# Optimization experiments

Hardware: AMD Instinct MI355X
Metric: run time of the kernel (lower is better)

Reference implementation:

```python
"""One inference step (DEPTH layers) of a hybrid decoder with Hymba-style parallel head groups.

Each layer: RMSNorm -> one combined input projection whose columns are split into
  [q (16 heads x 64) | k (4 kv heads x 64) | v (4 x 64) | conv GLU value (1024) | conv GLU gate (1024)];
  head group A: sliding-window (128) grouped-query attention with learned per-head sinks and
  partial rotary (first 16 of 64 dims, theta 500000), evaluated in banded 128-query blocks;
  head group B: Conformer convolution module (GLU -> causal depthwise conv width 31 -> LayerNorm over
  channels -> swish), whose closing pointwise projection is its rows of the shared output projection;
  concat(group A, group B) -> one output projection -> residual add;
  RMSNorm -> squared-ReLU MLP (4*D_MODEL) -> residual add.  Final RMSNorm.

Inputs:
  x_prompt   (BATCH, SEQ, D_MODEL)        positions 0..SEQ-1
  x_sample   (DEC_BATCH, DEC_SEQ, D_MODEL) positions PAST_LEN..PAST_LEN+DEC_SEQ-1
  cache_k    (DEPTH, DEC_BATCH, min(WINDOW, PAST_LEN), N_KV_HEADS, HEAD_DIM)  rotated keys of the last window positions
  cache_v    (DEPTH, DEC_BATCH, min(WINDOW, PAST_LEN), N_KV_HEADS, HEAD_DIM)
  cache_conv (DEPTH, DEC_BATCH, CONV_W-1, CONV_CH)   last GLU outputs (depthwise conv inputs)
  followed by the weights (leading DEPTH axis).
Output tuple:
  (y_prompt (BATCH, SEQ, D_MODEL),
   y_sample (DEC_BATCH, DEC_SEQ, D_MODEL),
   prompt_k (DEPTH, BATCH, WINDOW, N_KV_HEADS, HEAD_DIM), prompt_v (same),
   prompt_conv (DEPTH, BATCH, CONV_W-1, CONV_CH),
   sample_k (DEPTH, DEC_BATCH, min(WINDOW, PAST_LEN), N_KV_HEADS, HEAD_DIM), sample_v (same),
   sample_conv (DEPTH, DEC_BATCH, CONV_W-1, CONV_CH))
The sample buffers are the updated window / convolution buffers (old rows shifted out, new rows appended).
"""
import jax
import jax.numpy as jnp
from jax import lax

D_MODEL = 2048
BATCH = 16
SEQ = 2048
DEPTH = 1
DEC_BATCH = 128
DEC_SEQ = 1
PAST_LEN = 16384

HEAD_DIM = 64
N_HEADS = 16
N_KV_HEADS = 4
GROUP = N_HEADS // N_KV_HEADS
WINDOW = 128
BLOCK = WINDOW
ROT_DIM = HEAD_DIM // 4
ROPE_THETA = 500000.0
ATTN_SCALE = HEAD_DIM ** -0.5
Q_DIM = N_HEADS * HEAD_DIM
KV_DIM = N_KV_HEADS * HEAD_DIM
CONV_CH = D_MODEL - Q_DIM
CONV_W = 31
MIX_WIDTH = Q_DIM + CONV_CH
IN_DIM = Q_DIM + 2 * KV_DIM + 2 * CONV_CH
D_FF = 4 * D_MODEL
EPS = 1e-5


def _rms_norm(x, g):
    xf = x.astype(jnp.float32)
    y = xf * lax.rsqrt(jnp.mean(xf * xf, axis=-1, keepdims=True) + EPS)
    return (y * g.astype(jnp.float32)).astype(x.dtype)


def _partial_rope(x, pos):
    half = ROT_DIM // 2
    inv_freq = jnp.power(jnp.float32(ROPE_THETA), -jnp.arange(half, dtype=jnp.float32) * 2.0 / ROT_DIM)
    ang = pos.astype(jnp.float32)[:, None] * inv_freq[None, :]
    cos = jnp.cos(ang)[None, :, None, :]
    sin = jnp.sin(ang)[None, :, None, :]
    xr = x[..., :ROT_DIM].astype(jnp.float32)
    x1, x2 = xr[..., :half], xr[..., half:]
    rot = jnp.concatenate([x1 * cos - x2 * sin, x2 * cos + x1 * sin], axis=-1).astype(x.dtype)
    return jnp.concatenate([rot, x[..., ROT_DIM:]], axis=-1)


def _project_in(hn, w_in, b_in, pos):
    n, t, _ = hn.shape
    z = hn @ w_in + b_in
    o1, o2, o3, o4 = Q_DIM, Q_DIM + KV_DIM, Q_DIM + 2 * KV_DIM, Q_DIM + 2 * KV_DIM + CONV_CH
    q = z[..., :o1].reshape(n, t, N_HEADS, HEAD_DIM)
    k = z[..., o1:o2].reshape(n, t, N_KV_HEADS, HEAD_DIM)
    v = z[..., o2:o3].reshape(n, t, N_KV_HEADS, HEAD_DIM)
    u = z[..., o3:o4] * jax.nn.sigmoid(z[..., o4:])
    return _partial_rope(q, pos), _partial_rope(k, pos), v, u


def _sink_softmax(s, mask, sink):
    s = jnp.where(mask, s, -jnp.inf)
    m = jnp.maximum(jnp.max(s, axis=-1, keepdims=True), sink)
    p = jnp.exp(s - m)
    return p / (jnp.sum(p, axis=-1, keepdims=True) + jnp.exp(sink - m))


def _banded_window_attention(q, k, v, sinks):
    n, t = q.shape[:2]
    nb = t // BLOCK
    qb = q.reshape(n, nb, BLOCK, N_KV_HEADS, GROUP, HEAD_DIM)
    kb = k.reshape(n, nb, BLOCK, N_KV_HEADS, HEAD_DIM)
    vb = v.reshape(n, nb, BLOCK, N_KV_HEADS, HEAD_DIM)

    def with_prev(xb):
        prev = jnp.concatenate([jnp.zeros_like(xb[:, :1]), xb[:, :-1]], axis=1)
        return jnp.concatenate([prev, xb], axis=2)

    kk, vv = with_prev(kb), with_prev(vb)
    s = jnp.einsum('bnqhgd,bnshd->bnhgqs', qb, kk, preferred_element_type=jnp.float32) * ATTN_SCALE
    i = jnp.arange(BLOCK)[:, None]
    j = jnp.arange(2 * BLOCK)[None, :]
    rel = i + BLOCK - j
    band = (rel >= 0) & (rel < WINDOW)
    has_prev = (jnp.arange(nb) > 0)[:, None, None] | (j >= BLOCK)[None]
    mask = (band[None] & has_prev)[None, :, None, None]
    sink = sinks.astype(jnp.float32).reshape(1, 1, N_KV_HEADS, GROUP, 1, 1)
    p = _sink_softmax(s, mask, sink)
    o = jnp.einsum('bnhgqs,bnshd->bnqhgd', p.astype(v.dtype), vv)
    return o.reshape(n, t, Q_DIM)


def _window_cache_attention(q, k, v, buf_k, buf_v, sinks):
    n, t = q.shape[:2]
    wb = buf_k.shape[1]
    kk = jnp.concatenate([buf_k.astype(k.dtype), k], axis=1)
    vv = jnp.concatenate([buf_v.astype(v.dtype), v], axis=1)
    qg = q.reshape(n, t, N_KV_HEADS, GROUP, HEAD_DIM)
    s = jnp.einsum('bqhgd,bshd->bhgqs', qg, kk, preferred_element_type=jnp.float32) * ATTN_SCALE
    q_pos = PAST_LEN + jnp.arange(t)
    k_pos = PAST_LEN - wb + jnp.arange(wb + t)
    rel = q_pos[:, None] - k_pos[None, :]
    mask = ((rel >= 0) & (rel < WINDOW))[None, None, None]
    sink = sinks.astype(jnp.float32).reshape(1, N_KV_HEADS, GROUP, 1, 1)
    p = _sink_softmax(s, mask, sink)
    o = jnp.einsum('bhgqs,bshd->bqhgd', p.astype(vv.dtype), vv)
    return o.reshape(n, t, Q_DIM), kk[:, -wb:], vv[:, -wb:]


def _conv_branch(u_ext, conv_w, conv_b, ln_g, ln_b):
    y = lax.conv_general_dilated(
        u_ext, conv_w[:, None, :].astype(u_ext.dtype), window_strides=(1,), padding='VALID',
        dimension_numbers=('NWC', 'WIO', 'NWC'), feature_group_count=u_ext.shape[-1])
    y = (y + conv_b).astype(jnp.float32)
    mu = jnp.mean(y, axis=-1, keepdims=True)
    yc = y - mu
    var = jnp.mean(yc * yc, axis=-1, keepdims=True)
    yn = yc * lax.rsqrt(var + EPS) * ln_g.astype(jnp.float32) + ln_b.astype(jnp.float32)
    return (yn * jax.nn.sigmoid(yn)).astype(u_ext.dtype)


def _merge_and_mlp(h, attn_o, conv_o, w_out, b_out, norm2_g, w_up, w_down):
    h = h + jnp.concatenate([attn_o, conv_o], axis=-1) @ w_out + b_out
    hn = _rms_norm(h, norm2_g)
    return h + jnp.square(jax.nn.relu(hn @ w_up)) @ w_down


def setup_inputs(seed: int = 0) -> dict:
    key = jax.random.key(seed)
    ks = jax.random.split(key, 20)
    f32 = jnp.float32
    wb = min(WINDOW, PAST_LEN)
    nrm = lambda k, shape, scale: jax.random.normal(k, shape, f32) * scale
    return {
        'x_prompt': nrm(ks[0], (BATCH, SEQ, D_MODEL), 1.0),
        'x_sample': nrm(ks[1], (DEC_BATCH, DEC_SEQ, D_MODEL), 1.0),
        'cache_k': nrm(ks[2], (DEPTH, DEC_BATCH, wb, N_KV_HEADS, HEAD_DIM), 1.0),
        'cache_v': nrm(ks[3], (DEPTH, DEC_BATCH, wb, N_KV_HEADS, HEAD_DIM), 1.0),
        'cache_conv': nrm(ks[4], (DEPTH, DEC_BATCH, CONV_W - 1, CONV_CH), 0.5),
        'norm1_g': 1.0 + nrm(ks[5], (DEPTH, D_MODEL), 0.02),
        'w_in': nrm(ks[6], (DEPTH, D_MODEL, IN_DIM), D_MODEL ** -0.5),
        'b_in': nrm(ks[7], (DEPTH, IN_DIM), 0.02),
        'attn_sinks': nrm(ks[8], (DEPTH, N_HEADS), 0.5),
        'conv_w': nrm(ks[9], (DEPTH, CONV_W, CONV_CH), CONV_W ** -0.5),
        'conv_b': nrm(ks[10], (DEPTH, CONV_CH), 0.02),
        'conv_ln_g': 1.0 + nrm(ks[11], (DEPTH, CONV_CH), 0.02),
        'conv_ln_b': nrm(ks[12], (DEPTH, CONV_CH), 0.02),
        'w_out': nrm(ks[13], (DEPTH, MIX_WIDTH, D_MODEL), MIX_WIDTH ** -0.5),
        'b_out': nrm(ks[14], (DEPTH, D_MODEL), 0.02),
        'norm2_g': 1.0 + nrm(ks[15], (DEPTH, D_MODEL), 0.02),
        'w_up': nrm(ks[16], (DEPTH, D_MODEL, D_FF), D_MODEL ** -0.5),
        'w_down': nrm(ks[17], (DEPTH, D_FF, D_MODEL), D_FF ** -0.5),
        'final_norm_g': 1.0 + nrm(ks[18], (D_MODEL,), 0.02),
    }


def reference(x_prompt, x_sample, cache_k, cache_v, cache_conv, norm1_g, w_in, b_in, attn_sinks,
              conv_w, conv_b, conv_ln_g, conv_ln_b, w_out, b_out, norm2_g, w_up, w_down, final_norm_g):
    t_p = x_prompt.shape[1]
    t_s = x_sample.shape[1]
    pos_p = jnp.arange(t_p, dtype=jnp.int32)
    pos_s = PAST_LEN + jnp.arange(t_s, dtype=jnp.int32)
    wp = min(WINDOW, t_p)
    hp, hs = x_prompt, x_sample
    pk, pv, pc, sk, sv, sc = [], [], [], [], [], []
    for l in range(DEPTH):
        q, k, v, u = _project_in(_rms_norm(hp, norm1_g[l]), w_in[l], b_in[l], pos_p)
        a_o = _banded_window_attention(q, k, v, attn_sinks[l])
        c_o = _conv_branch(jnp.pad(u, ((0, 0), (CONV_W - 1, 0), (0, 0))),
                           conv_w[l], conv_b[l], conv_ln_g[l], conv_ln_b[l])
        hp = _merge_and_mlp(hp, a_o, c_o, w_out[l], b_out[l], norm2_g[l], w_up[l], w_down[l])
        pk.append(k[:, -wp:])
        pv.append(v[:, -wp:])
        pc.append(u[:, -(CONV_W - 1):])
        q, k, v, u = _project_in(_rms_norm(hs, norm1_g[l]), w_in[l], b_in[l], pos_s)
        a_o, nk, nv = _window_cache_attention(q, k, v, cache_k[l], cache_v[l], attn_sinks[l])
        u_ext = jnp.concatenate([cache_conv[l].astype(u.dtype), u], axis=1)
        c_o = _conv_branch(u_ext, conv_w[l], conv_b[l], conv_ln_g[l], conv_ln_b[l])
        hs = _merge_and_mlp(hs, a_o, c_o, w_out[l], b_out[l], norm2_g[l], w_up[l], w_down[l])
        sk.append(nk)
        sv.append(nv)
        sc.append(u_ext[:, -(CONV_W - 1):])
    y_prompt = _rms_norm(hp, final_norm_g)
    y_sample = _rms_norm(hs, final_norm_g)
    return (y_prompt, y_sample, jnp.stack(pk), jnp.stack(pv), jnp.stack(pc),
            jnp.stack(sk), jnp.stack(sv), jnp.stack(sc))
```

## Files before the change

### kernel.hip

```cpp
#include <hip/hip_runtime.h>
#include <hip/hip_cooperative_groups.h>
#include <cstdio>
#include <cstdint>
namespace cg = cooperative_groups;

#ifndef MK_LAUNCHES
#define MK_LAUNCHES 1
#endif

constexpr int DM = 2048, NBATCH = 16, SEQ = 2048, MP = NBATCH * SEQ, MS = 128, MR = MP + MS, RPAD = 33024;
constexpr int QD = 1024, KVD = 256, CCH = 1024, IN_DIM = 3584, DFF = 8192, CONVW = 31;
constexpr float EPS = 1e-5f;
constexpr float C2 = 0.125f * 1.4426950408889634f;
constexpr float LOG2E = 1.4426950408889634f;
constexpr size_t O_Y = 0, O_PK = 67371008, O_PV = 67895296, O_PC = 68419584, O_SK = 68911104, O_SV = 73105408, O_SC = 77299712;
constexpr size_t MiB = 1u << 20;
constexpr size_t WS_WIN = 0, WS_WOUT = 14 * MiB, WS_WUP = 22 * MiB, WS_WDN = 54 * MiB;
constexpr size_t WS_ROPE = 86 * MiB, WS_BPERM = 86 * MiB + 256 * 1024, WS_ROWSS = 86 * MiB + 512 * 1024, WS_ROWSS2 = 86 * MiB + 768 * 1024;
constexpr size_t WS_A = 88 * MiB;
constexpr size_t WS_Q = 217 * MiB;
constexpr size_t WS_K = WS_Q + (size_t)RPAD * 1024 * 2;
constexpr size_t WS_V = WS_K + (size_t)RPAD * 256 * 2;
constexpr size_t WS_U = WS_V + (size_t)RPAD * 256 * 2;
constexpr size_t WS_HB = WS_Q;
constexpr size_t WS_ACT = 379 * MiB;
static_assert(WS_U + (size_t)RPAD * 1024 * 2 <= WS_ACT && WS_HB + (size_t)RPAD * 2048 * 2 <= WS_ACT, "ws map");
static_assert(WS_ACT + (size_t)RPAD * 8192 * 2 <= 1024 * MiB, "ws map end");

namespace pg8 {
#define PG8_LAS __attribute__((address_space(3)))
typedef unsigned short bf16_t;
typedef short bf16x8 __attribute__((ext_vector_type(8)));
typedef float f32x4 __attribute__((ext_vector_type(4)));
typedef unsigned u32x4 __attribute__((ext_vector_type(4)));
constexpr int BM = 256, BK = 64, HALF = 128, HTB = HALF * BK * 2  , STAGE_BYTES = 8 * HTB, NXCD = 8, WGM = 8;

__host__ __device__ __forceinline__ int lds_byte(int r, int c) { const int st = (r >> 4) * 2 + (c >> 5), rr = r & 15, cc = c & 31, ob = rr * 64 + cc * 2; return st * 1024 + (ob ^ (((ob >> 9) & 1) << 5)); }
__host__ __device__ __forceinline__ void stage_rc(int b, int& R, int& C) { const int st = b / 1024, sb = b % 1024, swz = sb ^ (((sb >> 9) & 1) << 5); R = (st >> 1) * 16 + swz / 64; C = (st & 1) * 32 + (swz % 64) / 2; }
__host__ __device__ __forceinline__ int perm32(int rho) { const int n = rho >> 4, i = rho & 15; return 8 * (i >> 2) + 4 * n + (i & 3); }

struct Unit { int pm, pn; };
struct Gemm { const bf16_t* A; const bf16_t* Bt; int M, N, K; };

struct StaticOrder {
    int nM, nN, nwg, G, c;
    __host__ __device__ void init(int M, int N, int G_, int c_) { nM = M / BM; nN = N / BM; nwg = nM * nN; G = G_; c = c_; }
    __host__ __device__ bool next(int i, Unit& u) const {
        const long L = (long)i * G + c; if (L >= nwg) return false;
        int wgid = (int)L; { const int q = nwg / NXCD, r = nwg % NXCD, xcd = wgid % NXCD, off = wgid / NXCD; wgid = (xcd < r ? xcd * (q + 1) : r * (q + 1) + (xcd - r) * q) + off; }
        const int nig = WGM * nN, gid = wgid / nig, fm = gid * WGM, gsz = (nM - fm) < WGM ? (nM - fm) : WGM;
        u.pm = fm + ((wgid % nig) % gsz); u.pn = (wgid % nig) / gsz; return true;
    }
    __device__ __forceinline__ void a_ready(const Unit&) const {}
    __device__ __forceinline__ void done(const Unit&) const {}
};

typedef float f32x2_t __attribute__((ext_vector_type(2)));
typedef __bf16 bf16x2_t __attribute__((ext_vector_type(2)));
__device__ __forceinline__ unsigned pk2(float lo, float hi) { f32x2_t v = {lo, hi}; bf16x2_t b = __builtin_convertvector(v, bf16x2_t); return __builtin_bit_cast(unsigned, b); }
__device__ __forceinline__ u32x4 pk8(const f32x4& a, const f32x4& b) { u32x4 w; w.x = pk2(a[0], a[1]); w.y = pk2(a[2], a[3]); w.z = pk2(b[0], b[1]); w.w = pk2(b[2], b[3]); return w; }
__device__ __forceinline__ float sumsq8(const f32x4& a, const f32x4& b) { return ((a[0] * a[0] + a[1] * a[1]) + (a[2] * a[2] + a[3] * a[3])) + ((b[0] * b[0] + b[1] * b[1]) + (b[2] * b[2] + b[3] * b[3])); }

struct EpiIn {
    static constexpr bool PERM = true, AFTER_DRAIN = false;
    bf16_t *Q, *Kb, *Vp, *U; const float* bias; const float* rope; float* out;
    __device__ __forceinline__ void operator()(const f32x4 (&acc)[2][2][4][2], const Unit& u, int wr, int wc, int fr, int fq) const {
        const int pn = u.pn, colw = wc * 32 + 8 * fq;
        f32x4 bv[2][2];
#pragma unroll
        for (int bj = 0; bj < 2; ++bj)
#pragma unroll
            for (int n = 0; n < 2; ++n) bv[bj][n] = *(const f32x4*)(bias + pn * 256 + bj * HALF + colw + 4 * n);
        const bool dorope = (pn < 5) && ((wc & 1) == 0);
#pragma unroll
        for (int ai = 0; ai < 2; ++ai)
#pragma unroll
            for (int m = 0; m < 4; ++m) {
                const int row = u.pm * BM + ai * HALF + wr * 64 + m * 16 + fr;
                const bool isP = row < MP, isS = (!isP) && row < MR;
                const int t = row & (SEQ - 1), b = row >> 11;
                if (pn >= 6) {
                    const int c = (pn - 6) * 128 + colw;
                    f32x4 o[2];
#pragma unroll
                    for (int n = 0; n < 2; ++n) {
                        const f32x4 val = acc[ai][0][m][n] + bv[0][n], gate = acc[ai][1][m][n] + bv[1][n];
#pragma unroll
                        for (int e = 0; e < 4; ++e) o[n][e] = val[e] * __builtin_amdgcn_rcpf(1.0f + __expf(-gate[e]));
                    }
                    *(u32x4*)(U + (size_t)row * CCH + c) = pk8(o[0], o[1]);
                    float* dst = nullptr;
                    if (isP && t >= SEQ - 30) dst = out + O_PC + ((size_t)(b * 30 + t - (SEQ - 30))) * CCH + c;
                    if (isS) dst = out + O_SC + ((size_t)((row - MP) * 30 + 29)) * CCH + c;
                    if (dst) { *(f32x4*)dst = o[0]; *(f32x4*)(dst + 4) = o[1]; }
                } else {
                    f32x4 c0, c1, s0, s1;
                    if (dorope) { const float* rp = rope + (size_t)(isP ? t : SEQ) * 16; c0 = *(const f32x4*)rp; c1 = *(const f32x4*)(rp + 4); s0 = *(const f32x4*)(rp + 8); s1 = *(const f32x4*)(rp + 12);
                        if (fq == 0) { s0 = -s0; s1 = -s1; } }
#pragma unroll
                    for (int bj = 0; bj < 2; ++bj) {
                        f32x4 v0 = acc[ai][bj][m][0] + bv[bj][0], v1 = acc[ai][bj][m][1] + bv[bj][1];
                        if (dorope) {
                            f32x4 p0, p1;
#pragma unroll
                            for (int e = 0; e < 4; ++e) { p0[e] = __shfl_xor(v0[e], 16); p1[e] = __shfl_xor(v1[e], 16); }
                            if (fq < 2) { v0 = v0 * c0 + p0 * s0; v1 = v1 * c1 + p1 * s1; }
                        }
                        const int col = bj * HALF + colw;
                        const u32x4 w = pk8(v0, v1);
                        if (pn < 4) { *(u32x4*)(Q + (size_t)row * QD + pn * 256 + col) = w; }
                        else {
                            if (pn == 4) { *(u32x4*)(Kb + (size_t)row * KVD + col) = w; }
                            else if (isP) {
                                const int kvh = col >> 6, d = col & 63, kb = t >> 5, kap = t & 31;
                                const int i = kap & 3, hh = (kap >> 2) & 1, j = kap >> 3, s = j >> 1, e0 = 4 * (j & 1) + i;
                                bf16_t* vp = Vp + (size_t)(b * 4 + kvh) * (SEQ * 64) + (size_t)((((kb * 2 + (d >> 5)) * 2 + s) * 2 + hh) * 256) + (d & 31) * 8 + e0;
                                vp[0] = (bf16_t)(w.x & 0xffffu); vp[8] = (bf16_t)(w.x >> 16); vp[16] = (bf16_t)(w.y & 0xffffu); vp[24] = (bf16_t)(w.y >> 16);
                                vp[32] = (bf16_t)(w.z & 0xffffu); vp[40] = (bf16_t)(w.z >> 16); vp[48] = (bf16_t)(w.w & 0xffffu); vp[56] = (bf16_t)(w.w >> 16);
                            }
                            float* dst = nullptr;
                            if (isP && t >= SEQ - 128) dst = out + (pn == 4 ? O_PK : O_PV) + ((size_t)(b * 128 + t - (SEQ - 128))) * KVD + col;
                            if (isS) dst = out + (pn == 4 ? O_SK : O_SV) + ((size_t)((row - MP) * 128 + 127)) * KVD + col;
                            if (dst) { *(f32x4*)dst = v0; *(f32x4*)(dst + 4) = v1; }
                        }
                    }
                }
            }
    }
};

struct EpiOut {
    static constexpr bool PERM = true, AFTER_DRAIN = false;
    const float *xp, *xs, *bias; float* out; bf16_t* HB; float* rowss;
    __device__ __forceinline__ void operator()(const f32x4 (&acc)[2][2][4][2], const Unit& u, int wr, int wc, int fr, int fq) const {
        const int colb = u.pn * BM + wc * 32 + 8 * fq;
        f32x4 bv[2][2];
#pragma unroll
        for (int bj = 0; bj < 2; ++bj)
#pragma unroll
            for (int n = 0; n < 2; ++n) bv[bj][n] = *(const f32x4*)(bias + colb + bj * HALF + 4 * n);
#pragma unroll
        for (int ai = 0; ai < 2; ++ai)
#pragma unroll
            for (int m = 0; m < 4; ++m) {
                const int row = u.pm * BM + ai * HALF + wr * 64 + m * 16 + fr;
                const float* xr = row < MP ? xp + (size_t)row * DM : (row < MR ? xs + (size_t)(row - MP) * DM : nullptr);
                float ss = 0.f;
#pragma unroll
                for (int bj = 0; bj < 2; ++bj) {
                    const int col = colb + bj * HALF;
                    f32x4 v0 = acc[ai][bj][m][0] + bv[bj][0], v1 = acc[ai][bj][m][1] + bv[bj][1];
                    if (xr) { v0 += *(const f32x4*)(xr + col); v1 += *(const f32x4*)(xr + col + 4);
                        float* o = out + (size_t)row * DM + col; *(f32x4*)o = v0; *(f32x4*)(o + 4) = v1; }
                    *(u32x4*)(HB + (size_t)row * DM + col) = pk8(v0, v1);
                    ss += sumsq8(v0, v1);
                }
                ss += __shfl_xor(ss, 16); ss += __shfl_xor(ss, 32);
                if (fq == 0) unsafeAtomicAdd(rowss + row, ss);
            }
    }
};

struct EpiUp {
    static constexpr bool PERM = true, AFTER_DRAIN = false;
    bf16_t* ACT; const float* rowss;
    __device__ __forceinline__ void operator()(const f32x4 (&acc)[2][2][4][2], const Unit& u, int wr, int wc, int fr, int fq) const {
        const int colb = u.pn * BM + wc * 32 + 8 * fq;
#pragma unroll
        for (int ai = 0; ai < 2; ++ai)
#pragma unroll
            for (int m = 0; m < 4; ++m) {
                const int row = u.pm * BM + ai * HALF + wr * 64 + m * 16 + fr;
                const float rr = 1.0f / (rowss[row] * (1.0f / DM) + EPS);
#pragma unroll
                for (int bj = 0; bj < 2; ++bj) {
                    f32x4 v0 = acc[ai][bj][m][0], v1 = acc[ai][bj][m][1];
#pragma unroll
                    for (int e = 0; e < 4; ++e) { const float a = fmaxf(v0[e], 0.f), c = fmaxf(v1[e], 0.f); v0[e] = a * a * rr; v1[e] = c * c * rr; }
                    *(u32x4*)(ACT + (size_t)row * DFF + colb + bj * HALF) = pk8(v0, v1);
                }
            }
    }
};

struct EpiDown {
    static constexpr bool PERM = true, AFTER_DRAIN = false;
    float* out; float* rowss;
    __device__ __forceinline__ void operator()(const f32x4 (&acc)[2][2][4][2], const Unit& u, int wr, int wc, int fr, int fq) const {
        const int colb = u.pn * BM + wc * 32 + 8 * fq;
#pragma unroll
        for (int ai = 0; ai < 2; ++ai)
#pragma unroll
            for (int m = 0; m < 4; ++m) {
                const int row = u.pm * BM + ai * HALF + wr * 64 + m * 16 + fr;
                if (row < MR) {
                    float ss = 0.f;
#pragma unroll
                    for (int bj = 0; bj < 2; ++bj) {
                        float* o = out + (size_t)row * DM + colb + bj * HALF;
                        const f32x4 v0 = acc[ai][bj][m][0] + *(const f32x4*)o, v1 = acc[ai][bj][m][1] + *(const f32x4*)(o + 4);
                        *(f32x4*)o = v0; *(f32x4*)(o + 4) = v1;
                        ss += sumsq8(v0, v1);
                    }
                    ss += __shfl_xor(ss, 16); ss += __shfl_xor(ss, 32);
                    if (fq == 0) unsafeAtomicAdd(rowss + row, ss);
                }
            }
    }
};

template <class Epi, class Sched, bool ALIGN_EPI = false, bool SP2 = false>
__device__ __forceinline__ void gemm_phase(PG8_LAS unsigned char* lds, const Gemm g, const Sched& S, const Epi& E) {
    const int tid = threadIdx.x, wid = __builtin_amdgcn_readfirstlane(tid >> 6), lane = tid & 63, wr = wid >> 2, wc = wid & 3, fr = lane & 15, fq = lane >> 4;
    const int K = g.K, nt = K / BK;
    unsigned voffA[2], voffB[2];
#pragma unroll
    for (int i = 0; i < 2; ++i) { int R, C; stage_rc(tid * 16 + i * 8192, R, C); const int Rb = Epi::PERM ? ((R & ~31) + perm32(R & 31)) : R;
        voffA[i] = (unsigned)(R * K + C) * 2u; voffB[i] = (unsigned)(Rb * K + C) * 2u; }
    const size_t kstep = (size_t)(BK * 2);
    const size_t hstep = (size_t)HALF * K * 2;
    const size_t tstep = 2 * hstep;
    const unsigned ldsw = (unsigned)wid * 1024u;
    const int aoff = lds_byte(wr * 64 + fr, fq * 8), boff = lds_byte(wc * 32 + fr, fq * 8);
#define PG8_SA(b, h) (((b) * 2 + (h)) * HTB)
#define PG8_SB(b, h) ((4 + (b) * 2 + (h)) * HTB)
#define PG8_STAGE(bufoff, gbase, voff) do { _Pragma("unroll") for (int _i = 0; _i < 2; ++_i) \
        __builtin_amdgcn_global_load_lds((const unsigned*)((const char*)(gbase) + (voff)[_i]), (PG8_LAS unsigned*)(lds + (bufoff) + ldsw + _i * 8192), 16, 0, 0); } while (0)
#define PG8_LDA(dst, b, h) do { _Pragma("unroll") for (int m = 0; m < 4; ++m) _Pragma("unroll") for (int k = 0; k < 2; ++k) dst[m][k] = *(const PG8_LAS bf16x8*)(lds + PG8_SA(b, h) + aoff + m * 2048 + k * 1024); } while (0)
#define PG8_LDB(dst, b, h) do { _Pragma("unroll") for (int n = 0; n < 2; ++n) _Pragma("unroll") for (int k = 0; k < 2; ++k) dst[n][k] = *(const PG8_LAS bf16x8*)(lds + PG8_SB(b, h) + boff + n * 2048 + k * 1024); } while (0)
#define PG8_MMA(ai, bj, At, Bt) do { __builtin_amdgcn_s_setprio(1); _Pragma("unroll") for (int m = 0; m < 4; ++m) _Pragma("unroll") for (int n = 0; n < 2; ++n) _Pragma("unroll") for (int k = 0; k < 2; ++k) \
        acc[ai][bj][m][n] = __builtin_amdgcn_mfma_f32_16x16x32_bf16(Bt[n][k], At[m][k], acc[ai][bj][m][n], 0, 0, 0); __builtin_amdgcn_s_setprio(0); } while (0)
#define PG8_WAIT_V(n) asm volatile("s_waitcnt vmcnt(" #n ")" ::: "memory")
#define PG8_WAIT_L(n) asm volatile("s_waitcnt lgkmcnt(" #n ")" ::: "memory")
#define PG8_BAR __builtin_amdgcn_s_barrier()
#define PG8_SCHED __builtin_amdgcn_sched_barrier(0)
    Unit cur, nxt; int ui = 0;
    if (!S.next(0, cur)) return;
    f32x4 acc[2][2][4][2];
#pragma unroll
    for (int a = 0; a < 2; ++a)
#pragma unroll
        for (int b = 0; b < 2; ++b)
#pragma unroll
            for (int m = 0; m < 4; ++m)
#pragma unroll
                for (int n = 0; n < 2; ++n) acc[a][b][m][n] = (f32x4){0.f, 0.f, 0.f, 0.f};
    bf16x8 At[4][2], B0[2][2], B1[2][2];
    const char* cA = (const char*)g.A + (size_t)cur.pm * tstep; const char* cB = (const char*)g.Bt + (size_t)cur.pn * tstep;
    S.a_ready(cur);
    if constexpr (SP2) {
        PG8_STAGE(PG8_SB(0, 0), cB, voffB); PG8_STAGE(PG8_SB(0, 1), cB + hstep, voffB); PG8_STAGE(PG8_SA(0, 0), cA, voffA); PG8_STAGE(PG8_SA(0, 1), cA + hstep, voffA);
        if (wr == 1) PG8_BAR;
        PG8_WAIT_V(2); PG8_BAR;
        PG8_STAGE(PG8_SB(1, 0), cB + kstep, voffB); PG8_STAGE(PG8_SA(1, 0), cA + kstep, voffA); PG8_STAGE(PG8_SB(1, 1), cB + hstep + kstep, voffB);
        PG8_WAIT_V(6); PG8_BAR;
    } else {
        PG8_STAGE(PG8_SB(0, 0), cB, voffB); PG8_STAGE(PG8_SA(0, 0), cA, voffA); PG8_STAGE(PG8_SB(0, 1), cB + hstep, voffB); PG8_STAGE(PG8_SA(0, 1), cA + hstep, voffA);
        if (wr == 1) PG8_BAR;
        PG8_WAIT_V(4); PG8_BAR;
        PG8_STAGE(PG8_SB(1, 0), cB + kstep, voffB); PG8_STAGE(PG8_SA(1, 0), cA + kstep, voffA); PG8_STAGE(PG8_SB(1, 1), cB + hstep + kstep, voffB);
        PG8_WAIT_V(6); PG8_BAR;
    }
    for (;;) {
        const bool has_next = S.next(ui + 1, nxt);
        const char* nA = has_next ? (const char*)g.A + (size_t)nxt.pm * tstep : cA; const char* nB = has_next ? (const char*)g.Bt + (size_t)nxt.pn * tstep : cB;
        for (int t = 0; t < nt; t += 2) {
            const bool last = (t == nt - 2);
            const char* a1 = cA + (size_t)(t + 1) * kstep;
            const char* a2 = last ? nA : cA + (size_t)(t + 2) * kstep; const char* b2 = last ? nB : cB + (size_t)(t + 2) * kstep;
            const char* a3 = a2 + kstep; const char* b3 = b2 + kstep;
            if (last && has_next) S.a_ready(nxt);
            if constexpr (SP2) {
            PG8_LDB(B0, 0, 0); PG8_LDB(B1, 0, 1); PG8_SCHED; PG8_LDA(At, 0, 0); PG8_STAGE(PG8_SA(1, 1), a1 + hstep, voffA);
            PG8_WAIT_V(8); PG8_WAIT_L(0); PG8_BAR; PG8_MMA(0, 0, At, B0); PG8_MMA(0, 1, At, B1); PG8_BAR; PG8_SCHED;
            PG8_LDA(At, 0, 1); PG8_STAGE(PG8_SB(0, 0), b2, voffB); PG8_STAGE(PG8_SB(0, 1), b2 + hstep, voffB); PG8_STAGE(PG8_SA(0, 0), a2, voffA);
            PG8_WAIT_V(8); PG8_WAIT_L(0); PG8_BAR; PG8_MMA(1, 0, At, B0); PG8_MMA(1, 1, At, B1); PG8_BAR; PG8_SCHED;
            PG8_LDB(B0, 1, 0); PG8_LDB(B1, 1, 1); PG8_SCHED; PG8_LDA(At, 1, 0); PG8_STAGE(PG8_SA(0, 1), a2 + hstep, voffA);
            PG8_WAIT_V(8); PG8_WAIT_L(0); PG8_BAR; PG8_MMA(0, 0, At, B0); PG8_MMA(0, 1, At, B1); PG8_BAR; PG8_SCHED;
            PG8_LDA(At, 1, 1); PG8_STAGE(PG8_SB(1, 0), b3, voffB); PG8_STAGE(PG8_SB(1, 1), b3 + hstep, voffB); PG8_STAGE(PG8_SA(1, 0), a3, voffA);
            PG8_WAIT_V(8); PG8_WAIT_L(0); PG8_BAR; PG8_MMA(1, 0, At, B0); PG8_MMA(1, 1, At, B1); PG8_BAR; PG8_SCHED;
            } else {
            PG8_LDB(B0, 0, 0); PG8_SCHED; PG8_LDA(At, 0, 0); PG8_STAGE(PG8_SA(1, 1), a1 + hstep, voffA);
            PG8_WAIT_L(8); PG8_BAR; PG8_WAIT_L(0); PG8_MMA(0, 0, At, B0); PG8_BAR; PG8_SCHED;
            PG8_LDB(B1, 0, 1); PG8_STAGE(PG8_SB(0, 0), b2, voffB);
            PG8_BAR; PG8_WAIT_L(0); PG8_MMA(0, 1, At, B1); PG8_BAR;
            PG8_LDA(At, 0, 1); PG8_STAGE(PG8_SA(0, 0), a2, voffA);
            PG8_BAR; PG8_WAIT_L(0); PG8_MMA(1, 0, At, B0); PG8_BAR; PG8_SCHED;
            PG8_STAGE(PG8_SB(0, 1), b2 + hstep, voffB);
            PG8_WAIT_V(6); PG8_BAR; PG8_MMA(1, 1, At, B1); PG8_BAR;
            PG8_LDB(B0, 1, 0); PG8_SCHED; PG8_LDA(At, 1, 0); PG8_STAGE(PG8_SA(0, 1), a2 + hstep, voffA);
            PG8_WAIT_L(8); PG8_BAR; PG8_WAIT_L(0); PG8_MMA(0, 0, At, B0); PG8_BAR; PG8_SCHED;
            PG8_LDB(B1, 1, 1); PG8_STAGE(PG8_SB(1, 0), b3, voffB);
            PG8_BAR; PG8_WAIT_L(0); PG8_MMA(0, 1, At, B1); PG8_BAR;
            PG8_LDA(At, 1, 1); PG8_STAGE(PG8_SA(1, 0), a3, voffA);
            PG8_BAR; PG8_WAIT_L(0); PG8_MMA(1, 0, At, B0); PG8_BAR; PG8_SCHED;
            PG8_STAGE(PG8_SB(1, 1), b3 + hstep, voffB);
            PG8_WAIT_V(6); PG8_BAR; PG8_MMA(1, 1, At, B1); PG8_BAR;
            }
        }
        if constexpr (ALIGN_EPI) { if (wr == 0) PG8_BAR; }
        if constexpr (!Epi::AFTER_DRAIN) { E(acc, cur, wr, wc, fr, fq); S.done(cur); }
        if (!has_next) break;
#pragma unroll
        for (int a = 0; a < 2; ++a)
#pragma unroll
            for (int b = 0; b < 2; ++b)
#pragma unroll
                for (int m = 0; m < 4; ++m)
#pragma unroll
                    for (int n = 0; n < 2; ++n) acc[a][b][m][n] = (f32x4){0.f, 0.f, 0.f, 0.f};
        cur = nxt; cA = nA; cB = nB; ++ui;
        if constexpr (ALIGN_EPI) { if (wr == 1) PG8_BAR; }
    }
    PG8_WAIT_V(0);
    if constexpr (!ALIGN_EPI) { if (wr == 0) PG8_BAR; }
    PG8_BAR;
    if constexpr (Epi::AFTER_DRAIN) { E.fused(acc, cur, wr, wc, fr, fq, lds, wid, lane); S.done(cur); }
#undef PG8_SA
#undef PG8_SB
#undef PG8_STAGE
#undef PG8_LDA
#undef PG8_LDB
#undef PG8_MMA
#undef PG8_WAIT_V
#undef PG8_WAIT_L
#undef PG8_BAR
#undef PG8_SCHED
}
}

constexpr int RING_OFF = 0, RING_BYTES = 131072;
constexpr int LDS_BYTES = 147456;
constexpr int NWAVES = 8;
#define LAS __attribute__((address_space(3)))
typedef unsigned short bf16;
typedef unsigned v4u __attribute__((ext_vector_type(4)));
typedef unsigned v2u __attribute__((ext_vector_type(2)));
typedef float f32x4 __attribute__((ext_vector_type(4)));
typedef float f32x16 __attribute__((ext_vector_type(16)));
typedef short bf16x8 __attribute__((ext_vector_type(8)));
#define LDS_WAIT() asm volatile("s_waitcnt lgkmcnt(0)" ::: "memory")
using pg8::pk2;

__device__ __forceinline__ float wave_sum(float v) {
#pragma unroll
    for (int o = 1; o < 64; o <<= 1) v += __shfl_xor(v, o);
    return v;
}
__device__ __forceinline__ float wave_max(float v) {
#pragma unroll
    for (int o = 1; o < 64; o <<= 1) v = fmaxf(v, __shfl_xor(v, o));
    return v;
}
__device__ __forceinline__ float bf_lo(unsigned x) { return __uint_as_float(x << 16); }
__device__ __forceinline__ float bf_hi(unsigned x) { return __uint_as_float(x & 0xffff0000u); }

struct Frame {
    LAS unsigned char* lds;
    int tid, lane, wave, G;
    const float* in[19]; float* out; unsigned char* ws;
};

__device__ __forceinline__ void p0_transpose_item(const float* W, int K, int N, bf16* WT, int k0, int n0, int drow0, const float* kscale, LAS float* scr, int lane) {
#pragma unroll 8
    for (int i = 0; i < 32; ++i) { const int kk = 2 * i + (lane >> 5); float v = W[(size_t)(k0 + kk) * N + n0 + (lane & 31)]; if (kscale) v *= kscale[k0 + kk]; scr[kk * 33 + (lane & 31)] = v; }
    LDS_WAIT(); asm volatile("" ::: "memory");
    const int c = lane & 7;
#pragma unroll
    for (int j = 0; j < 4; ++j) { const int n = (lane >> 3) + 8 * j; const LAS float* s = scr + (8 * c) * 33 + n;
        v4u o; o.x = pk2(s[0 * 33], s[1 * 33]); o.y = pk2(s[2 * 33], s[3 * 33]); o.z = pk2(s[4 * 33], s[5 * 33]); o.w = pk2(s[6 * 33], s[7 * 33]);
        *(v4u*)(WT + (size_t)(drow0 + n) * K + k0 + 8 * c) = o; }
    LDS_WAIT(); asm volatile("" ::: "memory");
}
__device__ __forceinline__ int inproj_row(int n) {
    if (n < 1536) return n;
    if (n < 2560) { const int c = n - 1536; return 1536 + (c >> 7) * 256 + (c & 127); }
    const int c = n - 2560; return 1536 + (c >> 7) * 256 + 128 + (c & 127);
}
__device__ __forceinline__ void sincos_acc(float ang, float& c, float& s) {
    const double x = (double)ang;
    const double n = rint(x * 0.63661977236758134308);
    double r = fma(-n, 1.57079632679489655800, x); r = fma(-n, 6.12323399573676603587e-17, r);
    const int q = ((int)n) & 3;
    const double r2 = r * r;
    const double sp = r * (1.0 + r2 * (-1.0 / 6 + r2 * (1.0 / 120 + r2 * (-1.0 / 5040 + r2 * (1.0 / 362880 + r2 * (-1.0 / 39916800 + r2 * (1.0 / 6227020800.0)))))));
    const double cp = 1.0 + r2 * (-0.5 + r2 * (1.0 / 24 + r2 * (-1.0 / 720 + r2 * (1.0 / 40320 + r2 * (-1.0 / 3628800 + r2 * (1.0 / 479001600 + r2 * (-1.0 / 87178291200.0)))))));
    const double ss = (q == 0) ? sp : (q == 1) ? cp : (q == 2) ? -sp : -cp;
    const double cc = (q == 0) ? cp : (q == 1) ? -sp : (q == 2) ? -cp : sp;
    c = (float)cc; s = (float)ss;
}
__device__ __forceinline__ void p0_prologue(Frame& F) {
    LAS float* scr = (LAS float*)(F.lds + RING_OFF + F.wave * 16384);
    const int gw = blockIdx.x * NWAVES + F.wave, NGW = F.G * NWAVES;
    const int gt = blockIdx.x * (NWAVES * 64) + F.tid, NGT = F.G * NWAVES * 64;
    bf16* Win = (bf16*)(F.ws + WS_WIN); bf16* Wout = (bf16*)(F.ws + WS_WOUT); bf16* Wup = (bf16*)(F.ws + WS_WUP); bf16* Wdn = (bf16*)(F.ws + WS_WDN);
    { float* rope = (float*)(F.ws + WS_ROPE);
      for (int e = gt; e < (SEQ + 1) * 8; e += NGT) { const int p = e >> 3, i = e & 7; const float pos = (p < SEQ) ? (float)p : 16384.0f;
          const float invf[8] = {1.0f, 0.19392274474868576f, 0.03760603093086393f, 0.007292664737217109f, 0.001414213562373095f, 0.0002742481756762073f, 5.318295896944988e-05f, 1.031338537721246e-05f};
          float fsel = invf[0];
#pragma unroll
          for (int k = 1; k < 8; ++k) fsel = (i == k) ? invf[k] : fsel;
          const float ang = pos * fsel; float c, s; sincos_acc(ang, c, s); rope[p * 16 + i] = c; rope[p * 16 + 8 + i] = s; }
      float* bperm = (float*)(F.ws + WS_BPERM); const float* b_in = F.in[7];
      for (int n = gt; n < IN_DIM; n += NGT) bperm[inproj_row(n)] = b_in[n];
      float* rs = (float*)(F.ws + WS_ROWSS); float* rs2 = (float*)(F.ws + WS_ROWSS2);
      for (int r = gt; r < RPAD; r += NGT) { rs[r] = 0.f; rs2[r] = 0.f; } }
    constexpr int I_IN = (DM / 64) * (IN_DIM / 32), I_OUT = (DM / 64) * (DM / 32), I_UP = (DM / 64) * (DFF / 32), I_DN = (DFF / 64) * (DM / 32);
    constexpr int NITEMS = I_IN + I_OUT + I_UP + I_DN;
    for (int it = gw; it < NITEMS; it += NGW) {
        int r = it;
        if (r < I_IN) { const int nblk = IN_DIM / 32, kb = r / nblk, nb = r % nblk; p0_transpose_item(F.in[6], DM, IN_DIM, Win, 64 * kb, 32 * nb, inproj_row(32 * nb), nullptr, scr, F.lane); continue; } r -= I_IN;
        if (r < I_OUT) { const int nblk = DM / 32, kb = r / nblk, nb = r % nblk; p0_transpose_item(F.in[13], DM, DM, Wout, 64 * kb, 32 * nb, 32 * nb, nullptr, scr, F.lane); continue; } r -= I_OUT;
        if (r < I_UP) { const int nblk = DFF / 32, kb = r / nblk, nb = r % nblk; p0_transpose_item(F.in[16], DM, DFF, Wup, 64 * kb, 32 * nb, 32 * nb, F.in[15], scr, F.lane); continue; } r -= I_UP;
        { const int nblk = DM / 32, kb = r / nblk, nb = r % nblk; p0_transpose_item(F.in[17], DFF, DM, Wdn, 64 * kb, 32 * nb, 32 * nb, nullptr, scr, F.lane); }
    }
    bf16* XN = (bf16*)(F.ws + WS_A); const float* g1 = F.in[5];
    for (int m = gw; m < RPAD; m += NGW) {
        v2u* o8 = (v2u*)(XN + (size_t)m * DM) + F.lane;
        if (m >= MR) {
#pragma unroll
            for (int j = 0; j < 8; ++j) o8[64 * j] = (v2u){0u, 0u};
            continue; }
        const float* xrow = m < MP ? F.in[0] + (size_t)m * DM : F.in[1] + (size_t)(m - MP) * DM;
        const f32x4* xr = (const f32x4*)xrow + F.lane;
        f32x4 v[8]; float s = 0.f;
#pragma unroll
        for (int j = 0; j < 8; ++j) { v[j] = xr[64 * j]; s += (v[j].x * v[j].x + v[j].y * v[j].y) + (v[j].z * v[j].z + v[j].w * v[j].w); }
        const float rstd = 1.0f / sqrtf(wave_sum(s) * (1.0f / DM) + EPS);
#pragma unroll
        for (int j = 0; j < 8; ++j) { const f32x4 g = *((const f32x4*)g1 + F.lane + 64 * j);
            o8[64 * j] = (v2u){pk2(v[j].x * rstd * g.x, v[j].y * rstd * g.y), pk2(v[j].z * rstd * g.z, v[j].w * rstd * g.w)}; }
    }
}

#define MFMA32(a, b, c) __builtin_amdgcn_mfma_f32_32x32x16_bf16((a), (b), (c), 0, 0, 0)
__device__ __forceinline__ int crow(int r, int hi) { return (r & 3) + 8 * (r >> 2) + 4 * hi; }

__device__ __forceinline__ void attn_wave_unit(int b, int h, int qb, const bf16* Q, const bf16* Kb, const bf16* Vp, bf16* mix, float sink2, int lane) {
    const int r32 = lane & 31, hi = lane >> 5, kvh = h >> 2;
    const size_t row0 = (size_t)b * SEQ + qb * 32;
    bf16x8 qf[4];
#pragma unroll
    for (int d0 = 0; d0 < 4; ++d0) qf[d0] = *(const bf16x8*)(Q + (row0 + r32) * QD + h * 64 + d0 * 16 + hi * 8);
    f32x16 S[5];
#pragma unroll
    for (int jb = 0; jb < 5; ++jb) {
        const int kblk = qb - 4 + jb;
        f32x16 a;
#pragma unroll
        for (int r = 0; r < 16; ++r) a[r] = 0.f;
        if (kblk >= 0) {
            const bf16* kp = Kb + ((size_t)b * SEQ + kblk * 32 + r32) * KVD + kvh * 64 + hi * 8;
#pragma unroll
            for (int d0 = 0; d0 < 4; ++d0) a = MFMA32(*(const bf16x8*)(kp + d0 * 16), qf[d0], a);
        }
        S[jb] = a;
    }
    float mx = sink2;
#pragma unroll
    for (int jb = 0; jb < 5; ++jb) {
        const int kblk = qb - 4 + jb;
#pragma unroll
        for (int r = 0; r < 16; ++r) {
            float x = S[jb][r] * C2;
            bool ok = kblk >= 0;
            if (jb == 0) ok = ok && (crow(r, hi) > r32);
            if (jb == 4) ok = ok && (crow(r, hi) <= r32);
            x = ok ? x : -INFINITY;
            S[jb][r] = x; mx = fmaxf(mx, x);
        }
    }
    mx = fmaxf(mx, __shfl_xor(mx, 32));
    float l = 0.f;
#pragma unroll
    for (int jb = 0; jb < 5; ++jb)
#pragma unroll
        for (int r = 0; r < 16; ++r) { const float p = __builtin_amdgcn_exp2f(S[jb][r] - mx); S[jb][r] = p; l += p; }
    l += __shfl_xor(l, 32);
    l += __builtin_amdgcn_exp2f(sink2 - mx);
    f32x16 o[2];
#pragma unroll
    for (int r = 0; r < 16; ++r) { o[0][r] = 0.f; o[1][r] = 0.f; }
    const bf16* vplane = Vp + (size_t)(b * 4 + kvh) * (SEQ * 64) + lane * 8;
#pragma unroll
    for (int jb = 0; jb < 5; ++jb) {
        const int kblk = qb - 4 + jb;
        if (kblk >= 0) {
#pragma unroll
            for (int s = 0; s < 2; ++s) {
                v4u pw; pw.x = pk2(S[jb][8 * s + 0], S[jb][8 * s + 1]); pw.y = pk2(S[jb][8 * s + 2], S[jb][8 * s + 3]); pw.z = pk2(S[jb][8 * s + 4], S[jb][8 * s + 5]); pw.w = pk2(S[jb][8 * s + 6], S[jb][8 * s + 7]);
                const bf16x8 pf = __builtin_bit_cast(bf16x8, pw);
#pragma unroll
                for (int db = 0; db < 2; ++db) {
                    const bf16x8 vf = *(const bf16x8*)(vplane + (size_t)((kblk * 2 + db) * 2 + s) * 512);
                    o[db] = MFMA32(vf, pf, o[db]);
                }
            }
        }
    }
    const float inv = 1.0f / l;
    bf16* orow = mix + (row0 + r32) * DM + h * 64 + 4 * hi;
#pragma unroll
    for (int db = 0; db < 2; ++db)
#pragma unroll
        for (int g4 = 0; g4 < 4; ++g4) {
            v2u w; w.x = pk2(o[db][4 * g4 + 0] * inv, o[db][4 * g4 + 1] * inv); w.y = pk2(o[db][4 * g4 + 2] * inv, o[db][4 * g4 + 3] * inv);
            *(v2u*)(orow + 32 * db + 8 * g4) = w;
        }
}

__device__ __forceinline__ void sample_attn_unit(int sb, int h, const Frame& F, const bf16* Q, bf16* mix, bool docopy) {
    const int lane = F.lane, kvh = h >> 2;
    const float* cache_k = F.in[2]; const float* cache_v = F.in[3];
    float* sk = F.out + O_SK; float* sv = F.out + O_SV;
    const float sink2 = F.in[8][h] * LOG2E;
    const bf16* qrow = Q + (size_t)(MP + sb) * QD + h * 64;
    float sc[2];
#pragma unroll
    for (int half = 0; half < 2; ++half) {
        const int j = lane + 64 * half;
        const float* kr = (j < 127) ? cache_k + ((size_t)(sb * 128 + j + 1) * 4 + kvh) * 64 : sk + ((size_t)(sb * 128 + 127) * 4 + kvh) * 64;
        float* kd = sk + ((size_t)(sb * 128 + j) * 4 + kvh) * 64;
        float dot = 0.f;
#pragma unroll
        for (int d4 = 0; d4 < 16; ++d4) {
            const f32x4 kv = *(const f32x4*)(kr + d4 * 4);
            const v2u qq = *(const v2u*)(qrow + d4 * 4);
            dot += kv.x * bf_lo(qq.x) + kv.y * bf_hi(qq.x) + kv.z * bf_lo(qq.y) + kv.w * bf_hi(qq.y);
            if (docopy && j < 127) *(f32x4*)(kd + d4 * 4) = kv;
        }
        sc[half] = dot * C2;
    }
    const float mx = fmaxf(sink2, wave_max(fmaxf(sc[0], sc[1])));
    const float p0 = __builtin_amdgcn_exp2f(sc[0] - mx), p1 = __builtin_amdgcn_exp2f(sc[1] - mx);
    const float l = wave_sum(p0 + p1) + __builtin_amdgcn_exp2f(sink2 - mx);
    float o = 0.f;
#pragma unroll 4
    for (int j = 0; j < 128; ++j) {
        const float pj = __shfl(j < 64 ? p0 : p1, j & 63);
        const float* vr = (j < 127) ? cache_v + ((size_t)(sb * 128 + j + 1) * 4 + kvh) * 64 : sv + ((size_t)(sb * 128 + 127) * 4 + kvh) * 64;
        const float v = vr[lane];
        o += pj * v;
        if (docopy && j < 127) (sv + ((size_t)(sb * 128 + j) * 4 + kvh) * 64)[lane] = v;
    }
    const float r = o / l;
    const float r2 = __shfl_down(r, 1);
    if ((lane & 1) == 0) *(unsigned*)(mix + (size_t)(MP + sb) * DM + h * 64 + lane) = pk2(r, r2);
}

__device__ __forceinline__ void sample_conv_unit(int sb, const Frame& F, bf16* mix) {
    const int lane = F.lane;
    const float* cc = F.in[4] + (size_t)sb * 30 * CCH; const float* cw = F.in[9];
    float* sc = F.out + O_SC + (size_t)sb * 30 * CCH;
    f32x4 y[4];
#pragma unroll
    for (int k = 0; k < 4; ++k) {
        const int c = lane * 4 + 256 * k;
        f32x4 a = *(const f32x4*)(F.in[10] + c);
#pragma unroll 2
        for (int j = 0; j < 30; ++j) { const f32x4 uv = *(const f32x4*)(cc + (size_t)j * CCH + c); a += *(const f32x4*)(cw + (size_t)j * CCH + c) * uv; if (j >= 1) *(f32x4*)(sc + (size_t)(j - 1) * CCH + c) = uv; }
        const f32x4 un = *(const f32x4*)(sc + (size_t)29 * CCH + c);
        a += *(const f32x4*)(cw + (size_t)30 * CCH + c) * un;
        y[k] = a;
    }
    float s = 0.f;
#pragma unroll
    for (int k = 0; k < 4; ++k) s += (y[k].x + y[k].y) + (y[k].z + y[k].w);
    const float mu = wave_sum(s) * (1.0f / CCH);
    float q = 0.f;
#pragma unroll
    for (int k = 0; k < 4; ++k) { y[k] = y[k] - mu; q += (y[k].x * y[k].x + y[k].y * y[k].y) + (y[k].z * y[k].z + y[k].w * y[k].w); }
    const float rstd = 1.0f / sqrtf(wave_sum(q) * (1.0f / CCH) + EPS);
#pragma unroll
    for (int k = 0; k < 4; ++k) {
        const int c = lane * 4 + 256 * k;
        const f32x4 g = *(const f32x4*)(F.in[11] + c), bb = *(const f32x4*)(F.in[12] + c);
        f32x4 yn = y[k] * rstd * g + bb;
#pragma unroll
        for (int e = 0; e < 4; ++e) yn[e] = yn[e] * __builtin_amdgcn_rcpf(1.0f + __expf(-yn[e]));
        *(v2u*)(mix + (size_t)(MP + sb) * DM + QD + c) = (v2u){pk2(yn.x, yn.y), pk2(yn.z, yn.w)};
    }
}

__device__ __forceinline__ void conv_prompt_unit(int b, int t0, const Frame& F, const bf16* U, bf16* mix, const float (&w0)[CONVW], const float (&w1)[CONVW],
                                                  float cb0, float cb1, float lg0, float lg1, float lb0, float lb1) {
    const int c0 = 2 * F.tid;
    LAS float* red = (LAS float*)(F.lds + RING_OFF);
    const bf16* ub = U + (size_t)b * SEQ * CCH + c0;
    float win0[38], win1[38];
#pragma unroll
    for (int i = 0; i < 30; ++i) { const int t = t0 - 30 + i; const unsigned x = (t >= 0) ? *(const unsigned*)(ub + (size_t)t * CCH) : 0u; win0[i] = bf_lo(x); win1[i] = bf_hi(x); }
    for (int bt = 0; bt < 16; ++bt) {
        const int tb = t0 + bt * 8;
#pragma unroll
        for (int r = 0; r < 8; ++r) { const unsigned x = *(const unsigned*)(ub + (size_t)(tb + r) * CCH); win0[30 + r] = bf_lo(x); win1[30 + r] = bf_hi(x); }
        float y0[8], y1[8], st[16];
#pragma unroll
        for (int r = 0; r < 8; ++r) {
            float a0 = cb0, a1 = cb1;
#pragma unroll
            for (int j = 0; j < CONVW; ++j) { a0 += w0[j] * win0[r + j]; a1 += w1[j] * win1[r + j]; }
            y0[r] = a0; y1[r] = a1; st[2 * r] = a0 + a1; st[2 * r + 1] = a0 * a0 + a1 * a1;
        }
#pragma unroll
        for (int k = 0; k < 16; ++k) st[k] = wave_sum(st[k]);
        LAS float* rb = red + (bt & 1) * 128;
        if (F.lane == 0) {
#pragma unroll
            for (int k = 0; k < 16; ++k) rb[F.wave * 16 + k] = st[k];
        }
        __syncthreads();
#pragma unroll
        for (int k = 0; k < 16; ++k) { float s = 0.f;
#pragma unroll
            for (int w = 0; w < 8; ++w) s += rb[w * 16 + k];
            st[k] = s; }
#pragma unroll
        for (int r = 0; r < 8; ++r) {
            const float mu = st[2 * r] * (1.0f / CCH), var = fmaxf(st[2 * r + 1] * (1.0f / CCH) - mu * mu, 0.f), rstd = 1.0f / sqrtf(var + EPS);
            float a = (y0[r] - mu) * rstd * lg0 + lb0, c = (y1[r] - mu) * rstd * lg1 + lb1;
            a = a * __builtin_amdgcn_rcpf(1.0f + __expf(-a)); c = c * __builtin_amdgcn_rcpf(1.0f + __expf(-c));
            *(unsigned*)(mix + ((size_t)b * SEQ + tb + r) * DM + QD + c0) = pk2(a, c);
        }
#pragma unroll
        for (int i = 0; i < 30; ++i) { win0[i] = win0[i + 8]; win1[i] = win1[i + 8]; }
    }
    __syncthreads();
}

__device__ __forceinline__ void p2_mixers(Frame& F) {
    const bf16* Q = (const bf16*)(F.ws + WS_Q); const bf16* Kb = (const bf16*)(F.ws + WS_K); const bf16* Vp = (const bf16*)(F.ws + WS_V); const bf16* U = (const bf16*)(F.ws + WS_U);
    bf16* mix = (bf16*)(F.ws + WS_A);
    {
        const int c0 = 2 * F.tid;
        float w0[CONVW], w1[CONVW];
#pragma unroll
        for (int j = 0; j < CONVW; ++j) { const float2 wv = *(const float2*)(F.in[9] + (size_t)j * CCH + c0); w0[j] = wv.x; w1[j] = wv.y; }
        const float2 cb = *(const float2*)(F.in[10] + c0), lg = *(const float2*)(F.in[11] + c0), lb = *(const float2*)(F.in[12] + c0);
        for (int unit = blockIdx.x; unit < NBATCH * 16; unit += F.G) conv_prompt_unit(unit >> 4, (unit & 15) * 128, F, U, mix, w0, w1, cb.x, cb.y, lg.x, lg.y, lb.x, lb.y);
    }
    const int gw = blockIdx.x * NWAVES + F.wave, NGW = F.G * NWAVES;
    for (int au = gw; au < NBATCH * 4 * 64 * 4; au += NGW) {
        const int g = au & 3, qb = (au >> 2) & 63, kvh = (au >> 8) & 3, b = au >> 10, h = kvh * 4 + g;
        attn_wave_unit(b, h, qb, Q, Kb, Vp, mix, F.in[8][h] * LOG2E, F.lane);
    }
    for (int su = gw; su < MS * 16; su += NGW) { const int sb = su >> 4, h = su & 15; sample_attn_unit(sb, h, F, Q, mix, (h & 3) == 0); }
    for (int su = NGW - 1 - gw; su < MS; su += NGW) sample_conv_unit(su, F, mix);
    { const int gt = blockIdx.x * (NWAVES * 64) + F.tid, NGT = F.G * NWAVES * 64; v4u* mp = (v4u*)(mix + (size_t)MR * DM);
      for (int i = gt; i < (RPAD - MR) * DM / 8; i += NGT) mp[i] = (v4u){0u, 0u, 0u, 0u}; }
}

__device__ __forceinline__ void p6_final(Frame& F) {
    const int gw = blockIdx.x * NWAVES + F.wave, NGW = F.G * NWAVES;
    const float* rs2 = (const float*)(F.ws + WS_ROWSS2); const float* gf = F.in[18];
    f32x4 g[8];
#pragma unroll
    for (int j = 0; j < 8; ++j) g[j] = *((const f32x4*)gf + F.lane + 64 * j);
    for (int m = gw; m < MR; m += NGW) {
        const float r = 1.0f / sqrtf(rs2[m] * (1.0f / DM) + EPS);
        f32x4* xr = (f32x4*)(F.out + (size_t)m * DM) + F.lane;
#pragma unroll
        for (int j = 0; j < 8; ++j) { const f32x4 v = xr[64 * j]; xr[64 * j] = v * r * g[j]; }
    }
}

constexpr int NPHASE = 7;
struct Args { const float* in[19]; float* out; unsigned char* ws; int ph_lo, ph_hi; };
__global__ void __launch_bounds__(NWAVES * 64, 2) mk_fwd(Args args) {
    extern __shared__ __attribute__((aligned(16))) unsigned char lds[];
    Frame F;
    F.lds = (LAS unsigned char*)lds;
    F.tid = threadIdx.x; F.lane = F.tid & 63; F.wave = __builtin_amdgcn_readfirstlane(F.tid >> 6); F.G = gridDim.x;
#pragma unroll
    for (int i = 0; i < 19; ++i) F.in[i] = args.in[i];
    F.out = args.out; F.ws = args.ws;
    const int lo = args.ph_lo, hi = args.ph_hi;
#define IN(k) (lo <= (k) && (k) < hi)
#define SEAM(k) do { if (IN(k) && IN((k) + 1)) { cg::this_grid().sync(); } } while (0)
    bf16* Win = (bf16*)(F.ws + WS_WIN); bf16* Wout = (bf16*)(F.ws + WS_WOUT); bf16* Wup = (bf16*)(F.ws + WS_WUP); bf16* Wdn = (bf16*)(F.ws + WS_WDN);
    bf16* XA = (bf16*)(F.ws + WS_A); bf16* HB = (bf16*)(F.ws + WS_HB); bf16* ACT = (bf16*)(F.ws + WS_ACT);
    float* rowss = (float*)(F.ws + WS_ROWSS); float* rowss2 = (float*)(F.ws + WS_ROWSS2);

    if (IN(0)) { p0_prologue(F); }
    SEAM(0);
    if (IN(1)) {
        pg8::Gemm g{XA, Win, RPAD, IN_DIM, DM}; pg8::StaticOrder S; S.init(RPAD, IN_DIM, F.G, (int)blockIdx.x);
        pg8::EpiIn E{(bf16*)(F.ws + WS_Q), (bf16*)(F.ws + WS_K), (bf16*)(F.ws + WS_V), (bf16*)(F.ws + WS_U), (const float*)(F.ws + WS_BPERM), (const float*)(F.ws + WS_ROPE), F.out};
        pg8::gemm_phase<pg8::EpiIn, pg8::StaticOrder, true, true>(F.lds + RING_OFF, g, S, E);
    }
    SEAM(1);
    if (IN(2)) { p2_mixers(F); }
    SEAM(2);
    if (IN(3)) {
        pg8::Gemm g{XA, Wout, RPAD, DM, DM}; pg8::StaticOrder S; S.init(RPAD, DM, F.G, (int)blockIdx.x);
        pg8::EpiOut E{F.in[0], F.in[1], F.in[14], F.out, HB, rowss};
        pg8::gemm_phase<pg8::EpiOut, pg8::StaticOrder, true, true>(F.lds + RING_OFF, g, S, E);
    }
    SEAM(3);
    if (IN(4)) {
        pg8::Gemm g{HB, Wup, RPAD, DFF, DM}; pg8::StaticOrder S; S.init(RPAD, DFF, F.G, (int)blockIdx.x);
        pg8::EpiUp E{ACT, rowss};
        pg8::gemm_phase<pg8::EpiUp, pg8::StaticOrder, true, true>(F.lds + RING_OFF, g, S, E);
    }
    SEAM(4);
    if (IN(5)) {
        pg8::Gemm g{ACT, Wdn, RPAD, DM, DFF}; pg8::StaticOrder S; S.init(RPAD, DM, F.G, (int)blockIdx.x);
        pg8::EpiDown E{F.out, rowss2};
        pg8::gemm_phase<pg8::EpiDown, pg8::StaticOrder, true, true>(F.lds + RING_OFF, g, S, E);
    }
    SEAM(5);
    if (IN(6)) { p6_final(F); }
#undef IN
#undef SEAM
}

extern "C" void kernel_launch(void* const* d_in, const int* in_sizes, int n_in, void* d_out, int out_size, void* d_ws, size_t ws_size, hipStream_t stream) {
    static int grid = 0;
    if (grid == 0) {
        int dev = 0, cus = 0, per_cu = 0;
        (void)hipGetDevice(&dev);
        (void)hipDeviceGetAttribute(&cus, hipDeviceAttributeMultiprocessorCount, dev);
        if (hipFuncSetAttribute((const void*)mk_fwd, hipFuncAttributeMaxDynamicSharedMemorySize, LDS_BYTES) != hipSuccess) fprintf(stderr, "kernel_launch: hipFuncSetAttribute failed\n");
        if (hipOccupancyMaxActiveBlocksPerMultiprocessor(&per_cu, (const void*)mk_fwd, NWAVES * 64, LDS_BYTES) != hipSuccess || per_cu < 1) per_cu = 1;
        (void)hipGetLastError();
        if (cus <= 0) cus = 256;
        grid = cus * per_cu;
        if (n_in != 19 || ws_size < 1024 * MiB) fprintf(stderr, "kernel_launch: unexpected n_in %d / ws_size %zu\n", n_in, ws_size);
    }
    Args a{};
    for (int i = 0; i < 19; ++i) a.in[i] = (const float*)d_in[i];
    a.out = (float*)d_out; a.ws = (unsigned char*)d_ws;
#if MK_LAUNCHES == 1
    a.ph_lo = 0; a.ph_hi = NPHASE;
    void* params[] = {&a};
    hipError_t e = hipLaunchCooperativeKernel((const void*)mk_fwd, dim3(grid), dim3(NWAVES * 64), params, LDS_BYTES, stream);
    if (e != hipSuccess) fprintf(stderr, "cooperative launch failed: %s (grid %d)\n", hipGetErrorString(e), grid);
#else
    for (int p = 0; p < NPHASE; ++p) {
        a.ph_lo = p; a.ph_hi = p + 1;
        hipLaunchKernelGGL(mk_fwd, dim3(grid), dim3(NWAVES * 64), LDS_BYTES, stream, a);
    }
#endif
}
```

Measured before the change: 3.386 ms.

## Split decode rows into skinny GEMM paths, keep residual in bf16, retune attention/conv

Moves the 128 decode rows out of the big prompt GEMMs (M shrinks from the padded row count to the prompt rows) and handles them with dedicated skinny wave GEMM routines after each phase. The down projection now splits K and writes fp32 partials for the final norm. The prompt residual stream is kept in bf16 workspace instead of round-tripping fp32 output, with the final RMSNorm reading bf16. Attention preloads K/V fragments ahead of the MFMAs with scheduling barriers, and the conv branch uses packed float2 math, an explicit prefetch and a butterfly reduction. A probe macro for re-running the mixer phase is also added. Storing the residual in bf16 lowers precision of the outputs.

```diff
diff --git a/kernel.hip b/kernel.hip
--- a/kernel.hip
+++ b/kernel.hip
@@ -4,6 +4,9 @@
 #include <cstdint>
 namespace cg = cooperative_groups;
 
+#ifndef PROBE_REP
+#define PROBE_REP -1
+#endif
 #ifndef MK_LAUNCHES
 #define MK_LAUNCHES 1
 #endif
@@ -17,13 +20,14 @@
 constexpr size_t MiB = 1u << 20;
 constexpr size_t WS_WIN = 0, WS_WOUT = 14 * MiB, WS_WUP = 22 * MiB, WS_WDN = 54 * MiB;
 constexpr size_t WS_ROPE = 86 * MiB, WS_BPERM = 86 * MiB + 256 * 1024, WS_ROWSS = 86 * MiB + 512 * 1024, WS_ROWSS2 = 86 * MiB + 768 * 1024;
-constexpr size_t WS_A = 88 * MiB;
-constexpr size_t WS_Q = 217 * MiB;
+constexpr size_t WS_PART = 87 * MiB;
+constexpr size_t WS_A = 90 * MiB;
+constexpr size_t WS_Q = 219 * MiB;
 constexpr size_t WS_K = WS_Q + (size_t)RPAD * 1024 * 2;
 constexpr size_t WS_V = WS_K + (size_t)RPAD * 256 * 2;
 constexpr size_t WS_U = WS_V + (size_t)RPAD * 256 * 2;
 constexpr size_t WS_HB = WS_Q;
-constexpr size_t WS_ACT = 379 * MiB;
+constexpr size_t WS_ACT = 381 * MiB;
 static_assert(WS_U + (size_t)RPAD * 1024 * 2 <= WS_ACT && WS_HB + (size_t)RPAD * 2048 * 2 <= WS_ACT, "ws map");
 static_assert(WS_ACT + (size_t)RPAD * 8192 * 2 <= 1024 * MiB, "ws map end");
 
@@ -131,7 +135,7 @@
 
 struct EpiOut {
     static constexpr bool PERM = true, AFTER_DRAIN = false;
-    const float *xp, *xs, *bias; float* out; bf16_t* HB; float* rowss;
+    const float *xp, *bias; bf16_t* HB; float* rowss;
     __device__ __forceinline__ void operator()(const f32x4 (&acc)[2][2][4][2], const Unit& u, int wr, int wc, int fr, int fq) const {
         const int colb = u.pn * BM + wc * 32 + 8 * fq;
         f32x4 bv[2][2];
@@ -144,14 +148,12 @@
 #pragma unroll
             for (int m = 0; m < 4; ++m) {
                 const int row = u.pm * BM + ai * HALF + wr * 64 + m * 16 + fr;
-                const float* xr = row < MP ? xp + (size_t)row * DM : (row < MR ? xs + (size_t)(row - MP) * DM : nullptr);
+                const float* xr = xp + (size_t)row * DM;
                 float ss = 0.f;
 #pragma unroll
                 for (int bj = 0; bj < 2; ++bj) {
                     const int col = colb + bj * HALF;
-                    f32x4 v0 = acc[ai][bj][m][0] + bv[bj][0], v1 = acc[ai][bj][m][1] + bv[bj][1];
-                    if (xr) { v0 += *(const f32x4*)(xr + col); v1 += *(const f32x4*)(xr + col + 4);
-                        float* o = out + (size_t)row * DM + col; *(f32x4*)o = v0; *(f32x4*)(o + 4) = v1; }
+                    const f32x4 v0 = acc[ai][bj][m][0] + bv[bj][0] + *(const f32x4*)(xr + col), v1 = acc[ai][bj][m][1] + bv[bj][1] + *(const f32x4*)(xr + col + 4);
                     *(u32x4*)(HB + (size_t)row * DM + col) = pk8(v0, v1);
                     ss += sumsq8(v0, v1);
                 }
@@ -183,9 +185,11 @@
     }
 };
 
+__device__ __forceinline__ f32x4 bfx4_lo(const u32x4& w) { return (f32x4){__uint_as_float(w.x << 16), __uint_as_float(w.x & 0xffff0000u), __uint_as_float(w.y << 16), __uint_as_float(w.y & 0xffff0000u)}; }
+__device__ __forceinline__ f32x4 bfx4_hi(const u32x4& w) { return (f32x4){__uint_as_float(w.z << 16), __uint_as_float(w.z & 0xffff0000u), __uint_as_float(w.w << 16), __uint_as_float(w.w & 0xffff0000u)}; }
 struct EpiDown {
     static constexpr bool PERM = true, AFTER_DRAIN = false;
-    float* out; float* rowss;
+    const bf16_t* HB; bf16_t* YB; float* rowss;
     __device__ __forceinline__ void operator()(const f32x4 (&acc)[2][2][4][2], const Unit& u, int wr, int wc, int fr, int fq) const {
         const int colb = u.pn * BM + wc * 32 + 8 * fq;
 #pragma unroll
@@ -193,18 +197,17 @@
 #pragma unroll
             for (int m = 0; m < 4; ++m) {
                 const int row = u.pm * BM + ai * HALF + wr * 64 + m * 16 + fr;
-                if (row < MR) {
-                    float ss = 0.f;
-#pragma unroll
-                    for (int bj = 0; bj < 2; ++bj) {
-                        float* o = out + (size_t)row * DM + colb + bj * HALF;
-                        const f32x4 v0 = acc[ai][bj][m][0] + *(const f32x4*)o, v1 = acc[ai][bj][m][1] + *(const f32x4*)(o + 4);
-                        *(f32x4*)o = v0; *(f32x4*)(o + 4) = v1;
-                        ss += sumsq8(v0, v1);
-                    }
-                    ss += __shfl_xor(ss, 16); ss += __shfl_xor(ss, 32);
-                    if (fq == 0) unsafeAtomicAdd(rowss + row, ss);
+                float ss = 0.f;
+#pragma unroll
+                for (int bj = 0; bj < 2; ++bj) {
+                    const size_t off = (size_t)row * DM + colb + bj * HALF;
+                    const u32x4 hw = *(const u32x4*)(HB + off);
+                    const f32x4 v0 = acc[ai][bj][m][0] + bfx4_lo(hw), v1 = acc[ai][bj][m][1] + bfx4_hi(hw);
+                    *(u32x4*)(YB + off) = pk8(v0, v1);
+                    ss += sumsq8(v0, v1);
                 }
+                ss += __shfl_xor(ss, 16); ss += __shfl_xor(ss, 32);
+                if (fq == 0) unsafeAtomicAdd(rowss + row, ss);
             }
     }
 };
@@ -415,12 +418,8 @@
         { const int nblk = DM / 32, kb = r / nblk, nb = r % nblk; p0_transpose_item(F.in[17], DFF, DM, Wdn, 64 * kb, 32 * nb, 32 * nb, nullptr, scr, F.lane); }
     }
     bf16* XN = (bf16*)(F.ws + WS_A); const float* g1 = F.in[5];
-    for (int m = gw; m < RPAD; m += NGW) {
+    for (int m = gw; m < MR; m += NGW) {
         v2u* o8 = (v2u*)(XN + (size_t)m * DM) + F.lane;
-        if (m >= MR) {
-#pragma unroll
-            for (int j = 0; j < 8; ++j) o8[64 * j] = (v2u){0u, 0u};
-            continue; }
         const float* xrow = m < MP ? F.in[0] + (size_t)m * DM : F.in[1] + (size_t)(m - MP) * DM;
         const f32x4* xr = (const f32x4*)xrow + F.lane;
         f32x4 v[8]; float s = 0.f;
@@ -436,34 +435,51 @@
 #define MFMA32(a, b, c) __builtin_amdgcn_mfma_f32_32x32x16_bf16((a), (b), (c), 0, 0, 0)
 __device__ __forceinline__ int crow(int r, int hi) { return (r & 3) + 8 * (r >> 2) + 4 * hi; }
 
+#define SCHED_BAR() __builtin_amdgcn_sched_barrier(0)
 __device__ __forceinline__ void attn_wave_unit(int b, int h, int qb, const bf16* Q, const bf16* Kb, const bf16* Vp, bf16* mix, float sink2, int lane) {
-    const int r32 = lane & 31, hi = lane >> 5, kvh = h >> 2;
+    const int r32 = lane & 31, hi = lane >> 5, kvh = h >> 2, kb0 = qb - 4;
     const size_t row0 = (size_t)b * SEQ + qb * 32;
-    bf16x8 qf[4];
+    bf16x8 qf[4], kf[5][4];
 #pragma unroll
     for (int d0 = 0; d0 < 4; ++d0) qf[d0] = *(const bf16x8*)(Q + (row0 + r32) * QD + h * 64 + d0 * 16 + hi * 8);
+#pragma unroll
+    for (int jb = 0; jb < 5; ++jb) {
+        const int kblk = (kb0 + jb) > 0 ? (kb0 + jb) : 0;
+        const bf16* kp = Kb + ((size_t)b * SEQ + kblk * 32 + r32) * KVD + kvh * 64 + hi * 8;
+#pragma unroll
+        for (int d0 = 0; d0 < 4; ++d0) kf[jb][d0] = *(const bf16x8*)(kp + d0 * 16);
+    }
+    SCHED_BAR();
     f32x16 S[5];
 #pragma unroll
     for (int jb = 0; jb < 5; ++jb) {
-        const int kblk = qb - 4 + jb;
         f32x16 a;
 #pragma unroll
         for (int r = 0; r < 16; ++r) a[r] = 0.f;
-        if (kblk >= 0) {
-            const bf16* kp = Kb + ((size_t)b * SEQ + kblk * 32 + r32) * KVD + kvh * 64 + hi * 8;
-#pragma unroll
-            for (int d0 = 0; d0 < 4; ++d0) a = MFMA32(*(const bf16x8*)(kp + d0 * 16), qf[d0], a);
-        }
+#pragma unroll
+        for (int d0 = 0; d0 < 4; ++d0) a = MFMA32(kf[jb][d0], qf[d0], a);
         S[jb] = a;
     }
+    SCHED_BAR();
+    const bf16* vplane = Vp + (size_t)(b * 4 + kvh) * (SEQ * 64) + lane * 8;
+    bf16x8 vf[5][2][2];
+#pragma unroll
+    for (int jb = 0; jb < 5; ++jb) {
+        const int kblk = (kb0 + jb) > 0 ? (kb0 + jb) : 0;
+#pragma unroll
+        for (int s = 0; s < 2; ++s)
+#pragma unroll
+            for (int db = 0; db < 2; ++db) vf[jb][s][db] = *(const bf16x8*)(vplane + (size_t)((kblk * 2 + db) * 2 + s) * 512);
+    }
+    SCHED_BAR();
     float mx = sink2;
 #pragma unroll
     for (int jb = 0; jb < 5; ++jb) {
-        const int kblk = qb - 4 + jb;
+        const bool blk_ok = (kb0 + jb) >= 0;
 #pragma unroll
         for (int r = 0; r < 16; ++r) {
             float x = S[jb][r] * C2;
-            bool ok = kblk >= 0;
+            bool ok = blk_ok;
             if (jb == 0) ok = ok && (crow(r, hi) > r32);
             if (jb == 4) ok = ok && (crow(r, hi) <= r32);
             x = ok ? x : -INFINITY;
@@ -481,23 +497,15 @@
     f32x16 o[2];
 #pragma unroll
     for (int r = 0; r < 16; ++r) { o[0][r] = 0.f; o[1][r] = 0.f; }
-    const bf16* vplane = Vp + (size_t)(b * 4 + kvh) * (SEQ * 64) + lane * 8;
-#pragma unroll
-    for (int jb = 0; jb < 5; ++jb) {
-        const int kblk = qb - 4 + jb;
-        if (kblk >= 0) {
-#pragma unroll
-            for (int s = 0; s < 2; ++s) {
-                v4u pw; pw.x = pk2(S[jb][8 * s + 0], S[jb][8 * s + 1]); pw.y = pk2(S[jb][8 * s + 2], S[jb][8 * s + 3]); pw.z = pk2(S[jb][8 * s + 4], S[jb][8 * s + 5]); pw.w = pk2(S[jb][8 * s + 6], S[jb][8 * s + 7]);
-                const bf16x8 pf = __builtin_bit_cast(bf16x8, pw);
-#pragma unroll
-                for (int db = 0; db < 2; ++db) {
-                    const bf16x8 vf = *(const bf16x8*)(vplane + (size_t)((kblk * 2 + db) * 2 + s) * 512);
-                    o[db] = MFMA32(vf, pf, o[db]);
-                }
-            }
-        }
-    }
+#pragma unroll
+    for (int jb = 0; jb < 5; ++jb)
+#pragma unroll
+        for (int s = 0; s < 2; ++s) {
+            v4u pw; pw.x = pk2(S[jb][8 * s + 0], S[jb][8 * s + 1]); pw.y = pk2(S[jb][8 * s + 2], S[jb][8 * s + 3]); pw.z = pk2(S[jb][8 * s + 4], S[jb][8 * s + 5]); pw.w = pk2(S[jb][8 * s + 6], S[jb][8 * s + 7]);
+            const bf16x8 pf = __builtin_bit_cast(bf16x8, pw);
+#pragma unroll
+            for (int db = 0; db < 2; ++db) o[db] = MFMA32(vf[jb][s][db], pf, o[db]);
+        }
     const float inv = 1.0f / l;
     bf16* orow = mix + (row0 + r32) * DM + h * 64 + 4 * hi;
 #pragma unroll
@@ -535,7 +543,7 @@
     const float p0 = __builtin_amdgcn_exp2f(sc[0] - mx), p1 = __builtin_amdgcn_exp2f(sc[1] - mx);
     const float l = wave_sum(p0 + p1) + __builtin_amdgcn_exp2f(sink2 - mx);
     float o = 0.f;
-#pragma unroll 4
+#pragma unroll 16
     for (int j = 0; j < 128; ++j) {
         const float pj = __shfl(j < 64 ? p0 : p1, j & 63);
         const float* vr = (j < 127) ? cache_v + ((size_t)(sb * 128 + j + 1) * 4 + kvh) * 64 : sv + ((size_t)(sb * 128 + 127) * 4 + kvh) * 64;
@@ -553,16 +561,16 @@
     const float* cc = F.in[4] + (size_t)sb * 30 * CCH; const float* cw = F.in[9];
     float* sc = F.out + O_SC + (size_t)sb * 30 * CCH;
     f32x4 y[4];
-#pragma unroll
-    for (int k = 0; k < 4; ++k) {
-        const int c = lane * 4 + 256 * k;
-        f32x4 a = *(const f32x4*)(F.in[10] + c);
-#pragma unroll 2
-        for (int j = 0; j < 30; ++j) { const f32x4 uv = *(const f32x4*)(cc + (size_t)j * CCH + c); a += *(const f32x4*)(cw + (size_t)j * CCH + c) * uv; if (j >= 1) *(f32x4*)(sc + (size_t)(j - 1) * CCH + c) = uv; }
-        const f32x4 un = *(const f32x4*)(sc + (size_t)29 * CCH + c);
-        a += *(const f32x4*)(cw + (size_t)30 * CCH + c) * un;
-        y[k] = a;
-    }
+    const int cl = lane * 4;
+#pragma unroll
+    for (int k = 0; k < 4; ++k) { const f32x4 uv = *(const f32x4*)(cc + cl + 256 * k); y[k] = *(const f32x4*)(F.in[10] + cl + 256 * k) + *(const f32x4*)(cw + cl + 256 * k) * uv; }
+#pragma unroll 4
+    for (int j = 1; j < 30; ++j) {
+#pragma unroll
+        for (int k = 0; k < 4; ++k) { const int c = cl + 256 * k; const f32x4 uv = *(const f32x4*)(cc + (size_t)j * CCH + c); y[k] += *(const f32x4*)(cw + (size_t)j * CCH + c) * uv; *(f32x4*)(sc + (size_t)(j - 1) * CCH + c) = uv; }
+    }
+#pragma unroll
+    for (int k = 0; k < 4; ++k) { const int c = cl + 256 * k; y[k] += *(const f32x4*)(cw + (size_t)30 * CCH + c) * *(const f32x4*)(sc + (size_t)29 * CCH + c); }
     float s = 0.f;
 #pragma unroll
     for (int k = 0; k < 4; ++k) s += (y[k].x + y[k].y) + (y[k].z + y[k].w);
@@ -582,90 +590,235 @@
     }
 }
 
-__device__ __forceinline__ void conv_prompt_unit(int b, int t0, const Frame& F, const bf16* U, bf16* mix, const float (&w0)[CONVW], const float (&w1)[CONVW],
-                                                  float cb0, float cb1, float lg0, float lg1, float lb0, float lb1) {
+typedef float f32x2 __attribute__((ext_vector_type(2)));
+__device__ __forceinline__ void conv_prompt_unit(int b, int t0, const Frame& F, const bf16* U, bf16* mix, const f32x2 (&w)[CONVW], f32x2 cb, f32x2 lg, f32x2 lb) {
     const int c0 = 2 * F.tid;
     LAS float* red = (LAS float*)(F.lds + RING_OFF);
     const bf16* ub = U + (size_t)b * SEQ * CCH + c0;
-    float win0[38], win1[38];
-#pragma unroll
-    for (int i = 0; i < 30; ++i) { const int t = t0 - 30 + i; const unsigned x = (t >= 0) ? *(const unsigned*)(ub + (size_t)t * CCH) : 0u; win0[i] = bf_lo(x); win1[i] = bf_hi(x); }
+    f32x2 win[38];
+#pragma unroll
+    for (int i = 0; i < 30; ++i) { const int t = t0 - 30 + i; const unsigned x = (t >= 0) ? *(const unsigned*)(ub + (size_t)t * CCH) : 0u; win[i] = (f32x2){bf_lo(x), bf_hi(x)}; }
+    unsigned nx[8];
+#pragma unroll
+    for (int r = 0; r < 8; ++r) nx[r] = *(const unsigned*)(ub + (size_t)(t0 + r) * CCH);
+    const int lane = F.lane;
     for (int bt = 0; bt < 16; ++bt) {
         const int tb = t0 + bt * 8;
 #pragma unroll
-        for (int r = 0; r < 8; ++r) { const unsigned x = *(const unsigned*)(ub + (size_t)(tb + r) * CCH); win0[30 + r] = bf_lo(x); win1[30 + r] = bf_hi(x); }
-        float y0[8], y1[8], st[16];
+        for (int r = 0; r < 8; ++r) win[30 + r] = (f32x2){bf_lo(nx[r]), bf_hi(nx[r])};
+        if (bt + 1 < 16) {
+#pragma unroll
+            for (int r = 0; r < 8; ++r) nx[r] = *(const unsigned*)(ub + (size_t)(tb + 8 + r) * CCH);
+        }
+        f32x2 y[8]; float st[16];
 #pragma unroll
         for (int r = 0; r < 8; ++r) {
-            float a0 = cb0, a1 = cb1;
-#pragma unroll
-            for (int j = 0; j < CONVW; ++j) { a0 += w0[j] * win0[r + j]; a1 += w1[j] * win1[r + j]; }
-            y0[r] = a0; y1[r] = a1; st[2 * r] = a0 + a1; st[2 * r + 1] = a0 * a0 + a1 * a1;
-        }
-#pragma unroll
-        for (int k = 0; k < 16; ++k) st[k] = wave_sum(st[k]);
-        LAS float* rb = red + (bt & 1) * 128;
-        if (F.lane == 0) {
-#pragma unroll
-            for (int k = 0; k < 16; ++k) rb[F.wave * 16 + k] = st[k];
-        }
-        __syncthreads();
-#pragma unroll
-        for (int k = 0; k < 16; ++k) { float s = 0.f;
-#pragma unroll
-            for (int w = 0; w < 8; ++w) s += rb[w * 16 + k];
-            st[k] = s; }
+            f32x2 a = cb;
+#pragma unroll
+            for (int j = 0; j < CONVW; ++j) a += w[j] * win[r + j];
+            y[r] = a; const f32x2 a2 = a * a; st[2 * r] = a.x + a.y; st[2 * r + 1] = a2.x + a2.y;
+        }
+        { const bool b5 = lane & 32, b4 = lane & 16, b3 = lane & 8, b2 = lane & 4;
+          float s8[8], s4[4], s2[2], s1;
+#pragma unroll
+          for (int k = 0; k < 8; ++k) { const float snd = b5 ? st[k] : st[k + 8], kp = b5 ? st[k + 8] : st[k]; s8[k] = kp + __shfl_xor(snd, 32); }
+#pragma unroll
+          for (int k = 0; k < 4; ++k) { const float snd = b4 ? s8[k] : s8[k + 4], kp = b4 ? s8[k + 4] : s8[k]; s4[k] = kp + __shfl_xor(snd, 16); }
+#pragma unroll
+          for (int k = 0; k < 2; ++k) { const float snd = b3 ? s4[k] : s4[k + 2], kp = b3 ? s4[k + 2] : s4[k]; s2[k] = kp + __shfl_xor(snd, 8); }
+          { const float snd = b2 ? s2[0] : s2[1], kp = b2 ? s2[1] : s2[0]; s1 = kp + __shfl_xor(snd, 4); }
+          s1 += __shfl_xor(s1, 2); s1 += __shfl_xor(s1, 1);
+          LAS float* rb = red + (bt & 1) * 128;
+          if ((lane & 3) == 0) rb[F.wave * 16 + (lane >> 2)] = s1;
+          asm volatile("s_waitcnt lgkmcnt(0)" ::: "memory"); __builtin_amdgcn_s_barrier(); asm volatile("" ::: "memory");
+          f32x4 t4[4];
+#pragma unroll
+          for (int k = 0; k < 4; ++k) t4[k] = *(const LAS f32x4*)(rb + 4 * k);
+#pragma unroll
+          for (int wv = 1; wv < 8; ++wv)
+#pragma unroll
+              for (int k = 0; k < 4; ++k) t4[k] += *(const LAS f32x4*)(rb + wv * 16 + 4 * k);
+#pragma unroll
+          for (int k = 0; k < 16; ++k) st[k] = t4[k >> 2][k & 3];
+        }
 #pragma unroll
         for (int r = 0; r < 8; ++r) {
-            const float mu = st[2 * r] * (1.0f / CCH), var = fmaxf(st[2 * r + 1] * (1.0f / CCH) - mu * mu, 0.f), rstd = 1.0f / sqrtf(var + EPS);
-            float a = (y0[r] - mu) * rstd * lg0 + lb0, c = (y1[r] - mu) * rstd * lg1 + lb1;
-            a = a * __builtin_amdgcn_rcpf(1.0f + __expf(-a)); c = c * __builtin_amdgcn_rcpf(1.0f + __expf(-c));
-            *(unsigned*)(mix + ((size_t)b * SEQ + tb + r) * DM + QD + c0) = pk2(a, c);
-        }
-#pragma unroll
-        for (int i = 0; i < 30; ++i) { win0[i] = win0[i + 8]; win1[i] = win1[i + 8]; }
-    }
-    __syncthreads();
-}
-
-__device__ __forceinline__ void p2_mixers(Frame& F) {
+            const float mu = st[2 * r] * (1.0f / CCH), var = fmaxf(st[2 * r + 1] * (1.0f / CCH) - mu * mu, 0.f), rstd = __builtin_amdgcn_rsqf(var + EPS);
+            f32x2 a = (y[r] - mu) * (lg * rstd) + lb;
+            a.x = a.x * __builtin_amdgcn_rcpf(1.0f + __expf(-a.x)); a.y = a.y * __builtin_amdgcn_rcpf(1.0f + __expf(-a.y));
+            *(unsigned*)(mix + ((size_t)b * SEQ + tb + r) * DM + QD + c0) = pk2(a.x, a.y);
+        }
+#pragma unroll
+        for (int i = 0; i < 30; ++i) win[i] = win[i + 8];
+    }
+    asm volatile("s_waitcnt lgkmcnt(0)" ::: "memory"); __builtin_amdgcn_s_barrier(); asm volatile("" ::: "memory");
+}
+
+__device__ __forceinline__ void p2_mixers(Frame& F, int mask) {
     const bf16* Q = (const bf16*)(F.ws + WS_Q); const bf16* Kb = (const bf16*)(F.ws + WS_K); const bf16* Vp = (const bf16*)(F.ws + WS_V); const bf16* U = (const bf16*)(F.ws + WS_U);
     bf16* mix = (bf16*)(F.ws + WS_A);
-    {
+    if (mask & 1) {
         const int c0 = 2 * F.tid;
-        float w0[CONVW], w1[CONVW];
-#pragma unroll
-        for (int j = 0; j < CONVW; ++j) { const float2 wv = *(const float2*)(F.in[9] + (size_t)j * CCH + c0); w0[j] = wv.x; w1[j] = wv.y; }
-        const float2 cb = *(const float2*)(F.in[10] + c0), lg = *(const float2*)(F.in[11] + c0), lb = *(const float2*)(F.in[12] + c0);
-        for (int unit = blockIdx.x; unit < NBATCH * 16; unit += F.G) conv_prompt_unit(unit >> 4, (unit & 15) * 128, F, U, mix, w0, w1, cb.x, cb.y, lg.x, lg.y, lb.x, lb.y);
+        f32x2 w[CONVW];
+#pragma unroll
+        for (int j = 0; j < CONVW; ++j) w[j] = *(const f32x2*)(F.in[9] + (size_t)j * CCH + c0);
+        const f32x2 cb = *(const f32x2*)(F.in[10] + c0), lg = *(const f32x2*)(F.in[11] + c0), lb = *(const f32x2*)(F.in[12] + c0);
+        for (int unit = blockIdx.x; unit < NBATCH * 16; unit += F.G) conv_prompt_unit(unit >> 4, (unit & 15) * 128, F, U, mix, w, cb, lg, lb);
     }
     const int gw = blockIdx.x * NWAVES + F.wave, NGW = F.G * NWAVES;
-    for (int au = gw; au < NBATCH * 4 * 64 * 4; au += NGW) {
+    if (mask & 2) for (int au = gw; au < NBATCH * 4 * 64 * 4; au += NGW) {
         const int g = au & 3, qb = (au >> 2) & 63, kvh = (au >> 8) & 3, b = au >> 10, h = kvh * 4 + g;
         attn_wave_unit(b, h, qb, Q, Kb, Vp, mix, F.in[8][h] * LOG2E, F.lane);
     }
-    for (int su = gw; su < MS * 16; su += NGW) { const int sb = su >> 4, h = su & 15; sample_attn_unit(sb, h, F, Q, mix, (h & 3) == 0); }
-    for (int su = NGW - 1 - gw; su < MS; su += NGW) sample_conv_unit(su, F, mix);
-    { const int gt = blockIdx.x * (NWAVES * 64) + F.tid, NGT = F.G * NWAVES * 64; v4u* mp = (v4u*)(mix + (size_t)MR * DM);
-      for (int i = gt; i < (RPAD - MR) * DM / 8; i += NGT) mp[i] = (v4u){0u, 0u, 0u, 0u}; }
+    if (mask & 4) for (int su = gw; su < MS * 16; su += NGW) { const int sb = su >> 4, h = su & 15; sample_attn_unit(sb, h, F, Q, mix, (h & 3) == 0); }
+    if ((mask & 8) && F.wave == 7) for (int su = blockIdx.x; su < MS; su += F.G) sample_conv_unit(su, F, mix);
+}
+
+
+#define MFMA16(a, b, c) __builtin_amdgcn_mfma_f32_16x16x32_bf16((a), (b), (c), 0, 0, 0)
+template <int NT, int BS>
+__device__ __forceinline__ void skinny_wave(const bf16* A, int lda, const bf16* Bt, int ldb, const int (&brow)[NT], int k0, int klen, int R0, int lane, f32x4 (&acc)[NT]) {
+    const int fr = lane & 15, fq = lane >> 4;
+    const bf16* ap = A + (size_t)(R0 + fr) * lda + k0 + fq * 8;
+    const bf16* bp[NT];
+#pragma unroll
+    for (int t = 0; t < NT; ++t) { bp[t] = Bt + (size_t)(brow[t] + fr) * ldb + k0 + fq * 8; acc[t] = (f32x4){0.f, 0.f, 0.f, 0.f}; }
+    bf16x8 a[2][BS], bb[2][NT][BS];
+#define SK_LOAD(buf, kk) do { _Pragma("unroll") for (int i_ = 0; i_ < BS; ++i_) { a[buf][i_] = *(const bf16x8*)(ap + (kk) + 32 * i_); \
+        _Pragma("unroll") for (int t_ = 0; t_ < NT; ++t_) bb[buf][t_][i_] = *(const bf16x8*)(bp[t_] + (kk) + 32 * i_); } } while (0)
+#define SK_MMA(buf) do { _Pragma("unroll") for (int i_ = 0; i_ < BS; ++i_) _Pragma("unroll") for (int t_ = 0; t_ < NT; ++t_) acc[t_] = MFMA16(a[buf][i_], bb[buf][t_][i_], acc[t_]); } while (0)
+    const int bstep = 32 * BS, nb = klen / bstep;
+    SK_LOAD(0, 0);
+    for (int kb = 0; kb < nb; kb += 2) {
+        SK_LOAD(1, (kb + 1) * bstep); SCHED_BAR(); SK_MMA(0); SCHED_BAR();
+        const int nk = (kb + 2 < nb) ? (kb + 2) * bstep : 0;
+        SK_LOAD(0, nk); SCHED_BAR(); SK_MMA(1); SCHED_BAR();
+    }
+#undef SK_LOAD
+#undef SK_MMA
+}
+__device__ __forceinline__ bf16 f2bf1(float v) { return (bf16)(pk2(v, 0.f) & 0xffffu); }
+
+__device__ __forceinline__ void p1_sample(Frame& F) {
+    const bf16* XN = (const bf16*)(F.ws + WS_A); const bf16* Win = (const bf16*)(F.ws + WS_WIN);
+    const float* bperm = (const float*)(F.ws + WS_BPERM); const float* ropeS = (const float*)(F.ws + WS_ROPE) + (size_t)SEQ * 16;
+    bf16* Q = (bf16*)(F.ws + WS_Q);
+    const int lane = F.lane, fr = lane & 15, fq = lane >> 4, R0 = MP + 16 * F.wave;
+    for (int job = blockIdx.x; job < 160; job += F.G) {
+        if (job < 96) {
+            const int zc0 = (job < 80) ? job * 16 : 1280 + (job - 80) * 16;
+            const int brow[1] = {zc0}; f32x4 acc[1];
+            skinny_wave<1, 8>(XN, DM, Win, DM, brow, 0, DM, R0, lane, acc);
+            const float bias = bperm[zc0 + fr];
+            const bool rope = (job < 80) && ((job & 3) == 0);
+            const float rc = ropeS[fr & 7], rs = ropeS[8 + (fr & 7)];
+#pragma unroll
+            for (int i = 0; i < 4; ++i) {
+                const int sb = 16 * F.wave + 4 * fq + i;
+                float v = acc[0][i] + bias;
+                if (rope) { const float p = __shfl_xor(v, 8); v = (fr < 8) ? v * rc - p * rs : v * rc + p * rs; }
+                if (job < 64) Q[(size_t)(MP + sb) * QD + zc0 + fr] = f2bf1(v);
+                else if (job < 80) F.out[O_SK + ((size_t)sb * 128 + 127) * KVD + (zc0 - 1024) + fr] = v;
+                else F.out[O_SV + ((size_t)sb * 128 + 127) * KVD + (zc0 - 1280) + fr] = v;
+            }
+        } else {
+            const int c0 = (job - 96) * 16, r0 = 1536 + (c0 >> 7) * 256 + (c0 & 127);
+            const int brow[2] = {r0, r0 + 128}; f32x4 acc[2];
+            skinny_wave<2, 4>(XN, DM, Win, DM, brow, 0, DM, R0, lane, acc);
+            const float bv = bperm[r0 + fr], bg = bperm[r0 + 128 + fr];
+#pragma unroll
+            for (int i = 0; i < 4; ++i) {
+                const int sb = 16 * F.wave + 4 * fq + i;
+                const float val = acc[0][i] + bv, gate = acc[1][i] + bg;
+                F.out[O_SC + ((size_t)sb * 30 + 29) * CCH + c0 + fr] = val * __builtin_amdgcn_rcpf(1.0f + __expf(-gate));
+            }
+        }
+    }
+}
+__device__ __forceinline__ void p3_sample(Frame& F) {
+    const bf16* mix = (const bf16*)(F.ws + WS_A); const bf16* Wout = (const bf16*)(F.ws + WS_WOUT); bf16* HB = (bf16*)(F.ws + WS_HB);
+    float* rowss = (float*)(F.ws + WS_ROWSS);
+    const int lane = F.lane, fr = lane & 15, fq = lane >> 4, R0 = MP + 16 * F.wave;
+    for (int job = blockIdx.x; job < 128; job += F.G) {
+        const int brow[1] = {job * 16}; f32x4 acc[1];
+        skinny_wave<1, 8>(mix, DM, Wout, DM, brow, 0, DM, R0, lane, acc);
+        const int col = job * 16 + fr; const float bias = F.in[14][col];
+#pragma unroll
+        for (int i = 0; i < 4; ++i) {
+            const int sb = 16 * F.wave + 4 * fq + i;
+            const float v = acc[0][i] + bias + F.in[1][(size_t)sb * DM + col];
+            HB[(size_t)(MP + sb) * DM + col] = f2bf1(v);
+            float ss = v * v; ss += __shfl_xor(ss, 1); ss += __shfl_xor(ss, 2); ss += __shfl_xor(ss, 4); ss += __shfl_xor(ss, 8);
+            if (fr == 0) unsafeAtomicAdd(rowss + MP + sb, ss);
+        }
+    }
+}
+__device__ __forceinline__ void p4_sample(Frame& F) {
+    const bf16* HB = (const bf16*)(F.ws + WS_HB); const bf16* Wup = (const bf16*)(F.ws + WS_WUP); bf16* ACT = (bf16*)(F.ws + WS_ACT);
+    const float* rowss = (const float*)(F.ws + WS_ROWSS);
+    const int lane = F.lane, fr = lane & 15, fq = lane >> 4, R0 = MP + 16 * F.wave;
+    for (int job = blockIdx.x; job < 256; job += F.G) {
+        const int brow[2] = {job * 32, job * 32 + 16}; f32x4 acc[2];
+        skinny_wave<2, 4>(HB, DM, Wup, DM, brow, 0, DM, R0, lane, acc);
+#pragma unroll
+        for (int i = 0; i < 4; ++i) {
+            const int sb = 16 * F.wave + 4 * fq + i;
+            const float rr = 1.0f / (rowss[MP + sb] * (1.0f / DM) + EPS);
+#pragma unroll
+            for (int t = 0; t < 2; ++t) { const float a = fmaxf(acc[t][i], 0.f); ACT[(size_t)(MP + sb) * DFF + brow[t] + fr] = f2bf1(a * a * rr); }
+        }
+    }
+}
+__device__ __forceinline__ void p5_sample(Frame& F) {
+    const bf16* ACT = (const bf16*)(F.ws + WS_ACT); const bf16* Wdn = (const bf16*)(F.ws + WS_WDN); float* part = (float*)(F.ws + WS_PART);
+    const int lane = F.lane, fr = lane & 15, fq = lane >> 4, R0 = MP + 16 * F.wave;
+    for (int job = blockIdx.x; job < 256; job += F.G) {
+        const int ct = job & 127, kh = job >> 7;
+        const int brow[1] = {ct * 16}; f32x4 acc[1];
+        skinny_wave<1, 8>(ACT, DFF, Wdn, DFF, brow, kh * (DFF / 2), DFF / 2, R0, lane, acc);
+#pragma unroll
+        for (int i = 0; i < 4; ++i) { const int sb = 16 * F.wave + 4 * fq + i; part[((size_t)kh * MS + sb) * DM + ct * 16 + fr] = acc[0][i]; }
+    }
 }
 
 __device__ __forceinline__ void p6_final(Frame& F) {
     const int gw = blockIdx.x * NWAVES + F.wave, NGW = F.G * NWAVES;
     const float* rs2 = (const float*)(F.ws + WS_ROWSS2); const float* gf = F.in[18];
-    f32x4 g[8];
-#pragma unroll
-    for (int j = 0; j < 8; ++j) g[j] = *((const f32x4*)gf + F.lane + 64 * j);
-    for (int m = gw; m < MR; m += NGW) {
-        const float r = 1.0f / sqrtf(rs2[m] * (1.0f / DM) + EPS);
-        f32x4* xr = (f32x4*)(F.out + (size_t)m * DM) + F.lane;
-#pragma unroll
-        for (int j = 0; j < 8; ++j) { const f32x4 v = xr[64 * j]; xr[64 * j] = v * r * g[j]; }
+    const bf16* YB = (const bf16*)(F.ws + WS_A); const bf16* HB = (const bf16*)(F.ws + WS_HB);
+    {
+        f32x4 g[8];
+#pragma unroll
+        for (int j = 0; j < 4; ++j) { g[2 * j] = *(const f32x4*)(gf + (j * 64 + F.lane) * 8); g[2 * j + 1] = *(const f32x4*)(gf + (j * 64 + F.lane) * 8 + 4); }
+        for (int m = gw; m < MP; m += NGW) {
+            const float r = 1.0f / sqrtf(rs2[m] * (1.0f / DM) + EPS);
+            const v4u* yr = (const v4u*)(YB + (size_t)m * DM) + F.lane;
+            float* orow = F.out + (size_t)m * DM + F.lane * 8;
+            v4u yv[4];
+#pragma unroll
+            for (int j = 0; j < 4; ++j) yv[j] = yr[64 * j];
+#pragma unroll
+            for (int j = 0; j < 4; ++j) {
+                const f32x4 a = (f32x4){bf_lo(yv[j].x), bf_hi(yv[j].x), bf_lo(yv[j].y), bf_hi(yv[j].y)}, c = (f32x4){bf_lo(yv[j].z), bf_hi(yv[j].z), bf_lo(yv[j].w), bf_hi(yv[j].w)};
+                *(f32x4*)(orow + j * 512) = a * r * g[2 * j]; *(f32x4*)(orow + j * 512 + 4) = c * r * g[2 * j + 1];
+            }
+        }
+    }
+    for (int sb = NGW - 1 - gw; sb < MS; sb += NGW) {
+        f32x4* xr = (f32x4*)(F.out + (size_t)(MP + sb) * DM) + F.lane;
+        const v2u* hr = (const v2u*)(HB + (size_t)(MP + sb) * DM) + F.lane;
+        const f32x4* p0 = (const f32x4*)((const float*)(F.ws + WS_PART) + (size_t)sb * DM) + F.lane;
+        const f32x4* p1 = (const f32x4*)((const float*)(F.ws + WS_PART) + (size_t)(MS + sb) * DM) + F.lane;
+        f32x4 v[8]; float s = 0.f;
+#pragma unroll
+        for (int j = 0; j < 8; ++j) { const v2u hh = hr[64 * j]; v[j] = (f32x4){bf_lo(hh.x), bf_hi(hh.x), bf_lo(hh.y), bf_hi(hh.y)} + p0[64 * j] + p1[64 * j]; s += (v[j].x * v[j].x + v[j].y * v[j].y) + (v[j].z * v[j].z + v[j].w * v[j].w); }
+        const float r = 1.0f / sqrtf(wave_sum(s) * (1.0f / DM) + EPS);
+#pragma unroll
+        for (int j = 0; j < 8; ++j) xr[64 * j] = v[j] * r * *((const f32x4*)gf + F.lane + 64 * j);
     }
 }
 
 constexpr int NPHASE = 7;
-struct Args { const float* in[19]; float* out; unsigned char* ws; int ph_lo, ph_hi; };
+struct Args { const float* in[19]; float* out; unsigned char* ws; int ph_lo, ph_hi, p2mask, pad; };
 __global__ void __launch_bounds__(NWAVES * 64, 2) mk_fwd(Args args) {
     extern __shared__ __attribute__((aligned(16))) unsigned char lds[];
     Frame F;
@@ -684,29 +837,33 @@
     if (IN(0)) { p0_prologue(F); }
     SEAM(0);
     if (IN(1)) {
-        pg8::Gemm g{XA, Win, RPAD, IN_DIM, DM}; pg8::StaticOrder S; S.init(RPAD, IN_DIM, F.G, (int)blockIdx.x);
+        pg8::Gemm g{XA, Win, MP, IN_DIM, DM}; pg8::StaticOrder S; S.init(MP, IN_DIM, F.G, (int)blockIdx.x);
         pg8::EpiIn E{(bf16*)(F.ws + WS_Q), (bf16*)(F.ws + WS_K), (bf16*)(F.ws + WS_V), (bf16*)(F.ws + WS_U), (const float*)(F.ws + WS_BPERM), (const float*)(F.ws + WS_ROPE), F.out};
         pg8::gemm_phase<pg8::EpiIn, pg8::StaticOrder, true, true>(F.lds + RING_OFF, g, S, E);
+        p1_sample(F);
     }
     SEAM(1);
-    if (IN(2)) { p2_mixers(F); }
+    if (IN(2)) { p2_mixers(F, args.p2mask); }
     SEAM(2);
     if (IN(3)) {
-        pg8::Gemm g{XA, Wout, RPAD, DM, DM}; pg8::StaticOrder S; S.init(RPAD, DM, F.G, (int)blockIdx.x);
-        pg8::EpiOut E{F.in[0], F.in[1], F.in[14], F.out, HB, rowss};
+        pg8::Gemm g{XA, Wout, MP, DM, DM}; pg8::StaticOrder S; S.init(MP, DM, F.G, (int)blockIdx.x);
+        pg8::EpiOut E{F.in[0], F.in[14], HB, rowss};
         pg8::gemm_phase<pg8::EpiOut, pg8::StaticOrder, true, true>(F.lds + RING_OFF, g, S, E);
+        p3_sample(F);
     }
     SEAM(3);
     if (IN(4)) {
-        pg8::Gemm g{HB, Wup, RPAD, DFF, DM}; pg8::StaticOrder S; S.init(RPAD, DFF, F.G, (int)blockIdx.x);
+        pg8::Gemm g{HB, Wup, MP, DFF, DM}; pg8::StaticOrder S; S.init(MP, DFF, F.G, (int)blockIdx.x);
         pg8::EpiUp E{ACT, rowss};
         pg8::gemm_phase<pg8::EpiUp, pg8::StaticOrder, true, true>(F.lds + RING_OFF, g, S, E);
+        p4_sample(F);
     }
     SEAM(4);
     if (IN(5)) {
-        pg8::Gemm g{ACT, Wdn, RPAD, DM, DFF}; pg8::StaticOrder S; S.init(RPAD, DM, F.G, (int)blockIdx.x);
-        pg8::EpiDown E{F.out, rowss2};
+        pg8::Gemm g{ACT, Wdn, MP, DM, DFF}; pg8::StaticOrder S; S.init(MP, DM, F.G, (int)blockIdx.x);
+        pg8::EpiDown E{HB, XA, rowss2};
         pg8::gemm_phase<pg8::EpiDown, pg8::StaticOrder, true, true>(F.lds + RING_OFF, g, S, E);
+        p5_sample(F);
     }
     SEAM(5);
     if (IN(6)) { p6_final(F); }
@@ -729,7 +886,7 @@
     }
     Args a{};
     for (int i = 0; i < 19; ++i) a.in[i] = (const float*)d_in[i];
-    a.out = (float*)d_out; a.ws = (unsigned char*)d_ws;
+    a.out = (float*)d_out; a.ws = (unsigned char*)d_ws; a.p2mask = 15;
 #if MK_LAUNCHES == 1
     a.ph_lo = 0; a.ph_hi = NPHASE;
     void* params[] = {&a};
@@ -739,6 +896,7 @@
     for (int p = 0; p < NPHASE; ++p) {
         a.ph_lo = p; a.ph_hi = p + 1;
         hipLaunchKernelGGL(mk_fwd, dim3(grid), dim3(NWAVES * 64), LDS_BYTES, stream, a);
+        if (p == 2 && PROBE_REP > 0) { a.p2mask = PROBE_REP; hipLaunchKernelGGL(mk_fwd, dim3(grid), dim3(NWAVES * 64), LDS_BYTES, stream, a); a.p2mask = 15; }
     }
 #endif
 }
```

Result: faster. 3.067 ms (-9.4%).
